# Performance work log

Measured on AMD Instinct MI355X. Metric: run time of the kernel, lower is better.

## Reference

```python
"""One inference step of a 2-layer hybrid streaming encoder trunk (chunk-causal, CHUNK = 64).

Layer 0 (even): two parallel head groups that share one combined input projection and one
output projection:
  A: HGRN2 gated linear recurrence with 4 heads, a 128x128 state per head and a lower-bounded forget gate.
  B: S5-style complex-diagonal state space, 32 groups of 16 channels, each group driving 64 complex
     states (ZOH), run with an associative scan, followed by a GLU.
Layer 1 (odd): stick-breaking attention with 8 heads of 128 (strictly causal, no positional encoding).
Every layer: x += mixer(rmsnorm(x)); x += sqrelu_mlp(rmsnorm(x)). A final rmsnorm follows.
16 learned meta tokens are prepended to the prompt streams (positions 0..15) and dropped from y_prompt.

Inputs:
  x_prompt (BATCH, SEQ, D_MODEL), x_sample (DEC_BATCH, DEC_SEQ, D_MODEL)
  state_hgrn (N_EVEN, DEC_BATCH, A_HEADS, A_DK, A_DV)
  state_ssm_re, state_ssm_im (N_EVEN, DEC_BATCH, S5_GROUPS, S5_STATE)
  cache_k, cache_v (N_ODD, DEC_BATCH, PAST_LEN, C_HEADS, C_HD)
  weights as built by setup_inputs()
Returns the tuple:
  y_prompt (BATCH, SEQ, D_MODEL), y_sample (DEC_BATCH, DEC_SEQ, D_MODEL),
  new_hgrn_prompt (N_EVEN, BATCH, A_HEADS, A_DK, A_DV), new_hgrn_sample (N_EVEN, DEC_BATCH, A_HEADS, A_DK, A_DV),
  new_ssm_re_prompt, new_ssm_im_prompt (N_EVEN, BATCH, S5_GROUPS, S5_STATE),
  new_ssm_re_sample, new_ssm_im_sample (N_EVEN, DEC_BATCH, S5_GROUPS, S5_STATE),
  new_k_prompt, new_v_prompt (N_ODD, BATCH, N_META + SEQ, C_HEADS, C_HD),
  new_k_sample, new_v_sample (N_ODD, DEC_BATCH, DEC_SEQ, C_HEADS, C_HD)
"""
import math
import jax
import jax.numpy as jnp
from jax import lax

D_MODEL = 1024
BATCH = 8
SEQ = 4096
DEPTH = 2
DEC_BATCH = 8
DEC_SEQ = 64
PAST_LEN = 1024

CHUNK = 64
N_META = 16
N_EVEN = (DEPTH + 1) // 2
N_ODD = DEPTH // 2
A_HEADS = 4
A_DK = 128
A_WIDTH = D_MODEL // 2
A_DV = A_WIDTH // A_HEADS
A_QK = A_HEADS * A_DK
B_WIDTH = D_MODEL - A_WIDTH
S5_GROUP = 16
S5_GROUPS = B_WIDTH // S5_GROUP
S5_STATE = 64
EVEN_IN = 2 * A_QK + 2 * A_WIDTH + B_WIDTH
C_HEADS = 8
C_HD = D_MODEL // C_HEADS
C_WIDTH = C_HEADS * C_HD
SB_BLOCK = 128
D_FF = 4 * D_MODEL
EPS = 1e-6
DT_MIN = 1e-3
DT_MAX = 1e-1


def rmsnorm(x, g):
    xf = x.astype(jnp.float32)
    r = lax.rsqrt(jnp.mean(xf * xf, axis=-1, keepdims=True) + EPS)
    return (xf * r * g.astype(jnp.float32)).astype(x.dtype)


def heads(a, n):
    b, t, w = a.shape
    return a.reshape(b, t, n, w // n).transpose(0, 2, 1, 3)


def sq_relu_mlp(h, w_up, w_down):
    return jnp.square(jax.nn.relu(h @ w_up)) @ w_down


def hgrn_chunk(S0, q, k, logf, iv):
    L = q.shape[2]
    b = jnp.cumsum(logf, axis=2)
    causal = jnp.tril(jnp.ones((L, L), dtype=bool))[:, :, None]
    diff = b[:, :, :, None, :] - b[:, :, None, :, :]
    dec = jnp.where(causal, jnp.exp(jnp.where(causal, diff, 0.0)), 0.0)
    att = jnp.einsum('bhtsd,bhtd,bhsd->bhts', dec, q, k)
    o = (jnp.einsum('bhts,bhsv->bhtv', att, iv)
         + jnp.einsum('bhtd,bhdv->bhtv', q * jnp.exp(b), S0))
    b_last = b[:, :, -1]
    S = (jnp.exp(b_last)[..., None] * S0
         + jnp.einsum('bhsd,bhsv->bhdv', k * jnp.exp(b_last[:, :, None] - b), iv))
    return S, o


def hgrn_recur(q, k, logf, iv, S0, n_lead):
    S, o_lead = hgrn_chunk(S0, q[:, :, :n_lead], k[:, :, :n_lead], logf[:, :, :n_lead], iv[:, :, :n_lead])
    bsz, nh, T, _ = q.shape
    rest = T - n_lead
    if rest == 0:
        return o_lead, S
    nc = rest // CHUNK

    def to_chunks(a):
        return a[:, :, n_lead:].reshape(bsz, nh, nc, CHUNK, a.shape[-1]).transpose(2, 0, 1, 3, 4)

    def step(S_c, xs):
        return hgrn_chunk(S_c, xs[0], xs[1], xs[2], xs[3])

    S, o_rest = lax.scan(step, S, (to_chunks(q), to_chunks(k), to_chunks(logf), to_chunks(iv)))
    o_rest = o_rest.transpose(1, 2, 0, 3, 4).reshape(bsz, nh, rest, iv.shape[-1])
    return jnp.concatenate([o_lead, o_rest], axis=2), S


def cplx_scan(a_re, a_im, b_re, b_im):
    def combine(e1, e2):
        a1r, a1i, b1r, b1i = e1
        a2r, a2i, b2r, b2i = e2
        return (a2r * a1r - a2i * a1i,
                a2r * a1i + a2i * a1r,
                a2r * b1r - a2i * b1i + b2r,
                a2r * b1i + a2i * b1r + b2i)
    _, _, x_re, x_im = lax.associative_scan(combine, (a_re, a_im, b_re, b_im), axis=0)
    return x_re, x_im


def s5_mix(u, a_re, a_im, log_dt, b_re, b_im, c_re, c_im, d_skip, x0_re, x0_im):
    bsz, T, _ = u.shape
    f32 = jnp.float32
    uf = u.astype(f32).reshape(bsz, T, S5_GROUPS, S5_GROUP)
    ar = a_re.astype(f32)
    ai = a_im.astype(f32)
    dt = jnp.exp(log_dt.astype(f32))[:, None]
    mag = jnp.exp(dt * ar)
    abar_re = mag * jnp.cos(dt * ai)
    abar_im = mag * jnp.sin(dt * ai)
    den = ar * ar + ai * ai
    zr = ((abar_re - 1.0) * ar + abar_im * ai) / den
    zi = (abar_im * ar - (abar_re - 1.0) * ai) / den
    br = b_re.astype(f32)
    bi = b_im.astype(f32)
    bbar_re = zr[..., None] * br - zi[..., None] * bi
    bbar_im = zr[..., None] * bi + zi[..., None] * br
    bu_re = jnp.einsum('btgp,gnp->btgn', uf, bbar_re)
    bu_im = jnp.einsum('btgp,gnp->btgn', uf, bbar_im)
    if x0_re is not None:
        x0r = x0_re.astype(f32)
        x0i = x0_im.astype(f32)
        bu_re = bu_re.at[:, 0].add(abar_re * x0r - abar_im * x0i)
        bu_im = bu_im.at[:, 0].add(abar_re * x0i + abar_im * x0r)
    a_seq_re = jnp.broadcast_to(abar_re, (T, S5_GROUPS, S5_STATE))
    a_seq_im = jnp.broadcast_to(abar_im, (T, S5_GROUPS, S5_STATE))
    xs_re, xs_im = jax.vmap(cplx_scan, in_axes=(None, None, 0, 0))(a_seq_re, a_seq_im, bu_re, bu_im)
    y = (jnp.einsum('btgn,gpn->btgp', xs_re, c_re.astype(f32))
         - jnp.einsum('btgn,gpn->btgp', xs_im, c_im.astype(f32))
         + d_skip.astype(f32) * uf)
    return y.reshape(bsz, T, B_WIDTH), xs_re[:, -1], xs_im[:, -1]


def even_mixer(h, S0, x0_re, x0_im, n_lead, w_in, lb, g_norm, a_re, a_im, log_dt,
               b_re, b_im, c_re, c_im, d_skip, w_glu, w_out):
    bsz, T, _ = h.shape
    f32 = jnp.float32
    p = h @ w_in
    q, zf, iv, g, u = jnp.split(p, [A_QK, 2 * A_QK, 2 * A_QK + A_WIDTH, 2 * A_QK + 2 * A_WIDTH], axis=-1)
    fgate = lb + (1.0 - lb) * jax.nn.sigmoid(zf.astype(f32))
    logf = jnp.log(fgate)
    kk = 1.0 - fgate
    o_a, S = hgrn_recur(heads(q.astype(f32), A_HEADS), heads(kk, A_HEADS), heads(logf, A_HEADS),
                        heads(iv.astype(f32), A_HEADS), S0.astype(f32), n_lead)
    o_a = rmsnorm(o_a.transpose(0, 2, 1, 3), g_norm).reshape(bsz, T, A_WIDTH)
    o_a = (o_a * jax.nn.silu(g.astype(f32))).astype(h.dtype)
    y, xr, xi = s5_mix(u, a_re, a_im, log_dt, b_re, b_im, c_re, c_im, d_skip, x0_re, x0_im)
    yg = jax.nn.gelu(y, approximate=False).astype(h.dtype)
    o_b = yg * jax.nn.sigmoid(yg @ w_glu)
    out = jnp.concatenate([o_a, o_b], axis=-1) @ w_out
    return out, S, xr, xi


def sb_attend(q, k, v, q_pos, k_pos):
    z = jnp.einsum('bqhd,bkhd->bhqk', q.astype(jnp.float32), k.astype(jnp.float32)) * (C_HD ** -0.5)
    mask = k_pos[None, :] < q_pos[:, None]
    log_b = jax.nn.log_sigmoid(z)
    log_1mb = jnp.where(mask, log_b - z, 0.0)
    later = lax.cumsum(log_1mb, axis=3, reverse=True) - log_1mb
    w = jnp.where(mask, jnp.exp(log_b + later), 0.0)
    return jnp.einsum('bhqk,bkhd->bqhd', w, v.astype(jnp.float32))


def sb_qkv(h, w_in):
    bsz, T, _ = h.shape
    q, k, v = jnp.split(h @ w_in, 3, axis=-1)
    shp = (bsz, T, C_HEADS, C_HD)
    return q.reshape(shp), k.reshape(shp), v.reshape(shp)


def sb_prompt(h, w_in, w_out):
    bsz, T, _ = h.shape
    q, k, v = sb_qkv(h, w_in)
    pos = jnp.arange(T)
    o_meta = sb_attend(q[:, :N_META], k[:, :N_META], v[:, :N_META], pos[:N_META], pos[:N_META])
    nb = (T - N_META) // SB_BLOCK
    qb = q[:, N_META:].reshape(bsz, nb, SB_BLOCK, C_HEADS, C_HD).transpose(1, 0, 2, 3, 4)
    pb = pos[N_META:].reshape(nb, SB_BLOCK)
    ob = lax.map(lambda a: sb_attend(a[0], k, v, a[1], pos), (qb, pb))
    ob = ob.transpose(1, 0, 2, 3, 4).reshape(bsz, T - N_META, C_HEADS, C_HD)
    o = jnp.concatenate([o_meta, ob], axis=1).reshape(bsz, T, C_WIDTH).astype(h.dtype)
    return o @ w_out, k, v


def sb_sample(h, ck, cv, w_in, w_out):
    bsz, T, _ = h.shape
    past = ck.shape[1]
    q, k, v = sb_qkv(h, w_in)
    k_all = jnp.concatenate([ck.astype(k.dtype), k], axis=1)
    v_all = jnp.concatenate([cv.astype(v.dtype), v], axis=1)
    k_pos = jnp.arange(past + T)
    q_pos = past + jnp.arange(T)
    o = sb_attend(q, k_all, v_all, q_pos, k_pos).reshape(bsz, T, C_WIDTH).astype(h.dtype)
    return o @ w_out, k, v


def setup_inputs(seed: int = 0) -> dict:
    key = jax.random.key(seed)
    ks = jax.random.split(key, 32)
    f32 = jnp.float32
    nrm = lambda k, shp, s: jax.random.normal(k, shp, f32) * s
    n_idx = jnp.arange(S5_STATE, dtype=f32)
    return {
        'x_prompt': nrm(ks[0], (BATCH, SEQ, D_MODEL), 1.0),
        'x_sample': nrm(ks[1], (DEC_BATCH, DEC_SEQ, D_MODEL), 1.0),
        'state_hgrn': nrm(ks[2], (N_EVEN, DEC_BATCH, A_HEADS, A_DK, A_DV), 0.5),
        'state_ssm_re': nrm(ks[3], (N_EVEN, DEC_BATCH, S5_GROUPS, S5_STATE), 0.1),
        'state_ssm_im': nrm(ks[4], (N_EVEN, DEC_BATCH, S5_GROUPS, S5_STATE), 0.1),
        'cache_k': nrm(ks[5], (N_ODD, DEC_BATCH, PAST_LEN, C_HEADS, C_HD), 1.0),
        'cache_v': nrm(ks[6], (N_ODD, DEC_BATCH, PAST_LEN, C_HEADS, C_HD), 1.0),
        'meta_tokens': nrm(ks[7], (N_META, D_MODEL), 1.0),
        'ln_mix': 1.0 + nrm(ks[8], (DEPTH, D_MODEL), 0.01),
        'ln_mlp': 1.0 + nrm(ks[9], (DEPTH, D_MODEL), 0.01),
        'ln_final': 1.0 + nrm(ks[10], (D_MODEL,), 0.01),
        'w_in_even': nrm(ks[11], (N_EVEN, D_MODEL, EVEN_IN), D_MODEL ** -0.5),
        'hgrn_lb': nrm(ks[12], (N_EVEN + 1, A_QK), 1.0),
        'hgrn_norm': 1.0 + nrm(ks[13], (N_EVEN, A_DV), 0.01),
        'ssm_a_re': -0.5 + nrm(ks[14], (N_EVEN, S5_GROUPS, S5_STATE), 0.01),
        'ssm_a_im': math.pi * n_idx + nrm(ks[15], (N_EVEN, S5_GROUPS, S5_STATE), 0.01),
        'ssm_log_dt': jax.random.uniform(ks[16], (N_EVEN, S5_GROUPS), f32, math.log(DT_MIN), math.log(DT_MAX)),
        'ssm_b_re': nrm(ks[17], (N_EVEN, S5_GROUPS, S5_STATE, S5_GROUP), (2 * S5_GROUP) ** -0.5),
        'ssm_b_im': nrm(ks[18], (N_EVEN, S5_GROUPS, S5_STATE, S5_GROUP), (2 * S5_GROUP) ** -0.5),
        'ssm_c_re': nrm(ks[19], (N_EVEN, S5_GROUPS, S5_GROUP, S5_STATE), S5_STATE ** -0.5),
        'ssm_c_im': nrm(ks[20], (N_EVEN, S5_GROUPS, S5_GROUP, S5_STATE), S5_STATE ** -0.5),
        'ssm_d': nrm(ks[21], (N_EVEN, S5_GROUPS, S5_GROUP), 1.0),
        'w_glu': nrm(ks[22], (N_EVEN, B_WIDTH, B_WIDTH), B_WIDTH ** -0.5),
        'w_out_even': nrm(ks[23], (N_EVEN, A_WIDTH + B_WIDTH, D_MODEL), (A_WIDTH + B_WIDTH) ** -0.5),
        'w_in_odd': nrm(ks[24], (N_ODD, D_MODEL, 3 * C_WIDTH), D_MODEL ** -0.5),
        'w_out_odd': nrm(ks[25], (N_ODD, C_WIDTH, D_MODEL), C_WIDTH ** -0.5),
        'w_up': nrm(ks[26], (DEPTH, D_MODEL, D_FF), D_MODEL ** -0.5),
        'w_down': nrm(ks[27], (DEPTH, D_FF, D_MODEL), D_FF ** -0.5),
    }


def reference(x_prompt, x_sample, state_hgrn, state_ssm_re, state_ssm_im, cache_k, cache_v,
              meta_tokens, ln_mix, ln_mlp, ln_final, w_in_even, hgrn_lb, hgrn_norm,
              ssm_a_re, ssm_a_im, ssm_log_dt, ssm_b_re, ssm_b_im, ssm_c_re, ssm_c_im, ssm_d,
              w_glu, w_out_even, w_in_odd, w_out_odd, w_up, w_down):
    bsz = x_prompt.shape[0]
    meta = jnp.broadcast_to(meta_tokens.astype(x_prompt.dtype)[None], (bsz, N_META, D_MODEL))
    xp = jnp.concatenate([meta, x_prompt], axis=1)
    xs = x_sample
    lb_all = jnp.cumsum(jax.nn.softmax(hgrn_lb.astype(jnp.float32), axis=0), axis=0)
    hg_p, hg_s, sr_p, si_p, sr_s, si_s, k_p, v_p, k_s, v_s = [], [], [], [], [], [], [], [], [], []
    for l in range(DEPTH):
        j = l // 2
        hp = rmsnorm(xp, ln_mix[l])
        hs = rmsnorm(xs, ln_mix[l])
        if l % 2 == 0:
            shared = (w_in_even[j], lb_all[j], hgrn_norm[j], ssm_a_re[j], ssm_a_im[j], ssm_log_dt[j],
                      ssm_b_re[j], ssm_b_im[j], ssm_c_re[j], ssm_c_im[j], ssm_d[j], w_glu[j], w_out_even[j])
            S0p = jnp.zeros((bsz, A_HEADS, A_DK, A_DV), jnp.float32)
            op, Sp, xr_p, xi_p = even_mixer(hp, S0p, None, None, N_META, *shared)
            os_, Ss, xr_s, xi_s = even_mixer(hs, state_hgrn[j], state_ssm_re[j], state_ssm_im[j],
                                             xs.shape[1], *shared)
            hg_p.append(Sp)
            hg_s.append(Ss)
            sr_p.append(xr_p)
            si_p.append(xi_p)
            sr_s.append(xr_s)
            si_s.append(xi_s)
        else:
            op, kp, vp = sb_prompt(hp, w_in_odd[j], w_out_odd[j])
            os_, ks_, vs_ = sb_sample(hs, cache_k[j], cache_v[j], w_in_odd[j], w_out_odd[j])
            k_p.append(kp)
            v_p.append(vp)
            k_s.append(ks_)
            v_s.append(vs_)
        xp = xp + op
        xs = xs + os_
        xp = xp + sq_relu_mlp(rmsnorm(xp, ln_mlp[l]), w_up[l], w_down[l])
        xs = xs + sq_relu_mlp(rmsnorm(xs, ln_mlp[l]), w_up[l], w_down[l])
    y_prompt = rmsnorm(xp[:, N_META:], ln_final)
    y_sample = rmsnorm(xs, ln_final)
    new_hgrn_prompt = jnp.stack(hg_p, 0)
    new_hgrn_sample = jnp.stack(hg_s, 0)
    new_ssm_re_prompt = jnp.stack(sr_p, 0)
    new_ssm_im_prompt = jnp.stack(si_p, 0)
    new_ssm_re_sample = jnp.stack(sr_s, 0)
    new_ssm_im_sample = jnp.stack(si_s, 0)
    new_k_prompt = jnp.stack(k_p, 0)
    new_v_prompt = jnp.stack(v_p, 0)
    new_k_sample = jnp.stack(k_s, 0)
    new_v_sample = jnp.stack(v_s, 0)
    return (y_prompt, y_sample, new_hgrn_prompt, new_hgrn_sample, new_ssm_re_prompt, new_ssm_im_prompt,
            new_ssm_re_sample, new_ssm_im_sample, new_k_prompt, new_v_prompt, new_k_sample, new_v_sample)
```

## Files before the change

### kernel.hip

```cpp
#include <hip/hip_runtime.h>
#include <hip/hip_cooperative_groups.h>
#include <cstdio>
#include <cstdint>
namespace cg = cooperative_groups;
namespace pg8 {
#define PG8_LAS __attribute__((address_space(3)))
typedef unsigned short bf16_t;
typedef short bf16x8 __attribute__((ext_vector_type(8)));
typedef float f32x4 __attribute__((ext_vector_type(4)));
typedef unsigned u32x4 __attribute__((ext_vector_type(4)));
constexpr int BM = 256, BK = 64, HALF = 128, HTB = HALF * BK * 2  , STAGE_BYTES = 8 * HTB, NXCD = 8, WGM = 8;

__host__ __device__ __forceinline__ int lds_byte(int r, int c) { const int st = (r >> 4) * 2 + (c >> 5), rr = r & 15, cc = c & 31, ob = rr * 64 + cc * 2; return st * 1024 + (ob ^ (((ob >> 9) & 1) << 5)); }
__host__ __device__ __forceinline__ void stage_rc(int b, int& R, int& C) { const int st = b / 1024, sb = b % 1024, swz = sb ^ (((sb >> 9) & 1) << 5); R = (st >> 1) * 16 + swz / 64; C = (st & 1) * 32 + (swz % 64) / 2; }
__host__ __device__ __forceinline__ int perm32(int rho) { const int n = rho >> 4, i = rho & 15; return 8 * (i >> 2) + 4 * n + (i & 3); }

struct Unit { int pm, pn, kb, nk, part; };
struct Gemm { const bf16_t* A; const bf16_t* Bt; int M, N, K; float* part; };

struct StaticOrder {
    int nM, nN, nwg, G, c;
    __host__ __device__ void init(int M, int N, int G_, int c_) { nM = M / BM; nN = N / BM; nwg = nM * nN; G = G_; c = c_; }
    __host__ __device__ void map(int L, Unit& u) const {
        int wgid = L; { const int q = nwg / NXCD, r = nwg % NXCD, xcd = wgid % NXCD, off = wgid / NXCD; wgid = (xcd < r ? xcd * (q + 1) : r * (q + 1) + (xcd - r) * q) + off; }
        const int nig = WGM * nN, gid = wgid / nig, fm = gid * WGM, gsz = (nM - fm) < WGM ? (nM - fm) : WGM;
        u.pm = fm + ((wgid % nig) % gsz); u.pn = (wgid % nig) / gsz; u.kb = 0; u.nk = 0; u.part = -1;
    }
    __host__ __device__ bool next(int i, Unit& u) const {
        const long L = (long)i * G + c; if (L >= nwg) return false;
        map((int)L, u); return true;
    }
    __device__ __forceinline__ void a_ready(const Unit&) const {}
    __device__ __forceinline__ void done(const Unit&) const {}
};
template <class Epi, class Sched>
__device__ __forceinline__ void gemm_phase(PG8_LAS unsigned char* lds, const Gemm g, const Sched& S, const Epi& E) {
    const int tid = threadIdx.x, wid = __builtin_amdgcn_readfirstlane(tid >> 6), lane = tid & 63, wr = wid >> 2, wc = wid & 3, fr = lane & 15, fq = lane >> 4;
    const int K = g.K, nt = K / BK;
    unsigned voffA[2], voffB[2];
#pragma unroll
    for (int i = 0; i < 2; ++i) { int R, C; stage_rc(tid * 16 + i * 8192, R, C); const int Rb = Epi::PERM ? ((R & ~31) + perm32(R & 31)) : R;
        voffA[i] = (unsigned)(R * K + C) * 2u; voffB[i] = (unsigned)(Rb * K + C) * 2u; }
    const size_t kstep = (size_t)(BK * 2);
    const size_t hstep = (size_t)HALF * K * 2;
    const size_t tstep = 2 * hstep;
    const unsigned ldsw = (unsigned)wid * 1024u;
    const int aoff = lds_byte(wr * 64 + fr, fq * 8), boff = lds_byte(wc * 32 + fr, fq * 8);
#define PG8_SA(b, h) (((b) * 2 + (h)) * HTB)
#define PG8_SB(b, h) ((4 + (b) * 2 + (h)) * HTB)
#define PG8_STAGE(bufoff, gbase, voff) do { _Pragma("unroll") for (int _i = 0; _i < 2; ++_i) \
        __builtin_amdgcn_global_load_lds((const unsigned*)((const char*)(gbase) + (voff)[_i]), (PG8_LAS unsigned*)(lds + (bufoff) + ldsw + _i * 8192), 16, 0, 0); } while (0)
#define PG8_LDA(dst, b, h) do { _Pragma("unroll") for (int m = 0; m < 4; ++m) _Pragma("unroll") for (int k = 0; k < 2; ++k) dst[m][k] = *(const PG8_LAS bf16x8*)(lds + PG8_SA(b, h) + aoff + m * 2048 + k * 1024); } while (0)
#define PG8_LDB(dst, b, h) do { _Pragma("unroll") for (int n = 0; n < 2; ++n) _Pragma("unroll") for (int k = 0; k < 2; ++k) dst[n][k] = *(const PG8_LAS bf16x8*)(lds + PG8_SB(b, h) + boff + n * 2048 + k * 1024); } while (0)
#define PG8_MMA(ai, bj, At, Bt) do { __builtin_amdgcn_s_setprio(1); _Pragma("unroll") for (int m = 0; m < 4; ++m) _Pragma("unroll") for (int n = 0; n < 2; ++n) _Pragma("unroll") for (int k = 0; k < 2; ++k) \
        acc[ai][bj][m][n] = __builtin_amdgcn_mfma_f32_16x16x32_bf16(Bt[n][k], At[m][k], acc[ai][bj][m][n], 0, 0, 0); __builtin_amdgcn_s_setprio(0); } while (0)
#define PG8_WAIT_V(n) asm volatile("s_waitcnt vmcnt(" #n ")" ::: "memory")
#define PG8_WAIT_L(n) asm volatile("s_waitcnt lgkmcnt(" #n ")" ::: "memory")
#define PG8_BAR __builtin_amdgcn_s_barrier()
#define PG8_SCHED __builtin_amdgcn_sched_barrier(0)
    Unit cur, nxt; int ui = 0;
    if (!S.next(0, cur)) return;
    f32x4 acc[2][2][4][2];
#pragma unroll
    for (int a = 0; a < 2; ++a)
#pragma unroll
        for (int b = 0; b < 2; ++b)
#pragma unroll
            for (int m = 0; m < 4; ++m)
#pragma unroll
                for (int n = 0; n < 2; ++n) acc[a][b][m][n] = (f32x4){0.f, 0.f, 0.f, 0.f};
    bf16x8 At[4][2], B0[2][2], B1[2][2];
    const char* cA = (const char*)g.A + (size_t)cur.pm * tstep + (size_t)cur.kb * kstep; const char* cB = (const char*)g.Bt + (size_t)cur.pn * tstep + (size_t)cur.kb * kstep;
    S.a_ready(cur);
    PG8_STAGE(PG8_SB(0, 0), cB, voffB); PG8_STAGE(PG8_SA(0, 0), cA, voffA); PG8_STAGE(PG8_SB(0, 1), cB + hstep, voffB); PG8_STAGE(PG8_SA(0, 1), cA + hstep, voffA);
    if (wr == 1) PG8_BAR;
    PG8_WAIT_V(4); PG8_BAR;
    PG8_STAGE(PG8_SB(1, 0), cB + kstep, voffB); PG8_STAGE(PG8_SA(1, 0), cA + kstep, voffA); PG8_STAGE(PG8_SB(1, 1), cB + hstep + kstep, voffB);
    PG8_WAIT_V(6); PG8_BAR;
    for (;;) {
        const bool has_next = S.next(ui + 1, nxt);
        const char* nA = has_next ? (const char*)g.A + (size_t)nxt.pm * tstep + (size_t)nxt.kb * kstep : cA; const char* nB = has_next ? (const char*)g.Bt + (size_t)nxt.pn * tstep + (size_t)nxt.kb * kstep : cB;
        const int cnk = cur.nk ? cur.nk : nt;
        for (int t = 0; t < cnk; t += 2) {
            const bool last = (t == cnk - 2);
            const char* a1 = cA + (size_t)(t + 1) * kstep;
            const char* a2 = last ? nA : cA + (size_t)(t + 2) * kstep; const char* b2 = last ? nB : cB + (size_t)(t + 2) * kstep;
            const char* a3 = a2 + kstep; const char* b3 = b2 + kstep;
            if (last && has_next) S.a_ready(nxt);
            PG8_LDB(B0, 0, 0); PG8_SCHED; PG8_LDA(At, 0, 0); PG8_STAGE(PG8_SA(1, 1), a1 + hstep, voffA);
            PG8_WAIT_L(8); PG8_BAR; PG8_WAIT_L(0); PG8_MMA(0, 0, At, B0); PG8_BAR; PG8_SCHED;
            PG8_LDB(B1, 0, 1); PG8_STAGE(PG8_SB(0, 0), b2, voffB);
            PG8_BAR; PG8_WAIT_L(0); PG8_MMA(0, 1, At, B1); PG8_BAR;
            PG8_LDA(At, 0, 1); PG8_STAGE(PG8_SA(0, 0), a2, voffA);
            PG8_BAR; PG8_WAIT_L(0); PG8_MMA(1, 0, At, B0); PG8_BAR; PG8_SCHED;
            PG8_STAGE(PG8_SB(0, 1), b2 + hstep, voffB);
            PG8_WAIT_V(6); PG8_BAR; PG8_MMA(1, 1, At, B1); PG8_BAR;
            PG8_LDB(B0, 1, 0); PG8_SCHED; PG8_LDA(At, 1, 0); PG8_STAGE(PG8_SA(0, 1), a2 + hstep, voffA);
            PG8_WAIT_L(8); PG8_BAR; PG8_WAIT_L(0); PG8_MMA(0, 0, At, B0); PG8_BAR; PG8_SCHED;
            PG8_LDB(B1, 1, 1); PG8_STAGE(PG8_SB(1, 0), b3, voffB);
            PG8_BAR; PG8_WAIT_L(0); PG8_MMA(0, 1, At, B1); PG8_BAR;
            PG8_LDA(At, 1, 1); PG8_STAGE(PG8_SA(1, 0), a3, voffA);
            PG8_BAR; PG8_WAIT_L(0); PG8_MMA(1, 0, At, B0); PG8_BAR; PG8_SCHED;
            PG8_STAGE(PG8_SB(1, 1), b3 + hstep, voffB);
            PG8_WAIT_V(6); PG8_BAR; PG8_MMA(1, 1, At, B1); PG8_BAR;
        }
        if constexpr (!Epi::AFTER_DRAIN) {
            if (cur.part < 0) E(acc, cur, wr, wc, fr, fq);
            else { f32x4* pp = (f32x4*)g.part + (size_t)cur.part * 32 * 512 + tid;
#pragma unroll
                for (int a = 0; a < 2; ++a)
#pragma unroll
                    for (int b = 0; b < 2; ++b)
#pragma unroll
                        for (int m = 0; m < 4; ++m)
#pragma unroll
                            for (int n = 0; n < 2; ++n) pp[(size_t)(((a * 2 + b) * 4 + m) * 2 + n) * 512] = acc[a][b][m][n]; }
            S.done(cur); }
        if (!has_next) break;
#pragma unroll
        for (int a = 0; a < 2; ++a)
#pragma unroll
            for (int b = 0; b < 2; ++b)
#pragma unroll
                for (int m = 0; m < 4; ++m)
#pragma unroll
                    for (int n = 0; n < 2; ++n) acc[a][b][m][n] = (f32x4){0.f, 0.f, 0.f, 0.f};
        cur = nxt; cA = nA; cB = nB; ++ui;
    }
    PG8_WAIT_V(0);
    if (wr == 0) PG8_BAR;
    PG8_BAR;
    if constexpr (Epi::AFTER_DRAIN) { E.fused(acc, cur, wr, wc, fr, fq, lds, wid, lane); S.done(cur); }
#undef PG8_SA
#undef PG8_SB
#undef PG8_STAGE
#undef PG8_LDA
#undef PG8_LDB
#undef PG8_MMA
#undef PG8_WAIT_V
#undef PG8_WAIT_L
#undef PG8_BAR
#undef PG8_SCHED
}
}
using pg8::bf16_t; using pg8::bf16x8; using pg8::f32x4; using pg8::Unit;
typedef float f32x16 __attribute__((ext_vector_type(16)));
typedef float f32x2v __attribute__((ext_vector_type(2)));
typedef unsigned u32x2 __attribute__((ext_vector_type(2)));
typedef unsigned u32x4v __attribute__((ext_vector_type(4)));
#define LAS __attribute__((address_space(3)))
#define DI __device__ __forceinline__

constexpr int DM = 1024, TP = 4112, NTP = 8 * TP  , NTS = 512, NT = NTP + NTS  , MP = 33536  ;
constexpr int NITEM_H = 2112;
constexpr int NCOL = NT / 16;
constexpr float EPSN = 1e-6f;
constexpr size_t O_YP = 0, O_YS = O_YP + (size_t)8 * 4096 * 1024, O_HGP = O_YS + 524288, O_HGS = O_HGP + 524288, O_SRP = O_HGS + 524288, O_SIP = O_SRP + 16384,
                 O_SRS = O_SIP + 16384, O_SIS = O_SRS + 16384, O_KP = O_SIS + 16384, O_VP = O_KP + (size_t)NTP * 1024, O_KS = O_VP + (size_t)NTP * 1024, O_VS = O_KS + 524288, O_END = O_VS + 524288;

struct Prm {
    const float *x_prompt, *x_sample, *state_hgrn, *ssm_re0, *ssm_im0, *cache_k, *cache_v, *meta, *ln_mix, *ln_mlp, *ln_final, *w_in_even, *hgrn_lb, *hgrn_norm,
        *a_re, *a_im, *log_dt, *b_re, *b_im, *c_re, *c_im, *ssm_d, *w_glu, *w_out_even, *w_in_odd, *w_out_odd, *w_up, *w_down;
    float* out;
    bf16_t *Wt1, *Wglu, *Wo0, *Wup0, *Wdn0, *Wqkv, *Wo1, *Wup1, *Wdn1;
    bf16_t* XB; float* SSQ; float* LB; float* KTAB; bf16_t* TG; bf16_t* HT; float* A16;
    bf16_t *Qh, *IV, *GS, *U; unsigned short* LOGF; bf16_t* UT; float* AL; float* XLOC; bf16_t* XPREV; bf16_t* YG; bf16_t* CAT;
    bf16_t* H;
    bf16_t *Q, *KP, *KS, *VTP, *VTS, *O; unsigned* BAR;
};

DI unsigned pk2(float lo, float hi) { unsigned r; asm volatile("v_cvt_pk_bf16_f32 %0, %1, %2" : "=v"(r) : "v"(lo), "v"(hi)); return r; }
DI float bflo(unsigned u) { return __uint_as_float(u << 16); }
DI float bfhi(unsigned u) { return __uint_as_float(u & 0xffff0000u); }
DI float bf2f(unsigned short b) { return __uint_as_float(((unsigned)b) << 16); }
DI unsigned short f2bf(float f) { return (unsigned short)(pk2(f, 0.f) & 0xffffu); }
DI unsigned pkh2(float lo, float hi) { union { _Float16 h[2]; unsigned u; } x; x.h[0] = (_Float16)lo; x.h[1] = (_Float16)hi; return x.u; }
DI float h2f(unsigned short h) { union { unsigned short s; _Float16 h; } x; x.s = h; return (float)x.h; }
DI float wave_sum(float v) {
#pragma unroll
    for (int o = 1; o < 64; o <<= 1) v += __shfl_xor(v, o);
    return v;
}
DI float fexp(float x) { return __expf(x); }
DI float sigm(float x) { return __builtin_amdgcn_rcpf(1.f + __expf(-x)); }
DI float row_rinv(const float* SSQ, int row) {
    const f32x4* s = (const f32x4*)(SSQ + (size_t)row * 16); f32x4 a = s[0] + s[1] + s[2] + s[3];
    return rsqrtf(((a.x + a.y) + (a.z + a.w)) * (1.f / 1024.f) + EPSN);
}
DI void rinv8(const float* SSQ, int row0, int fq, float (&r)[2][4]) {
    f32x4 v[2][4];
#pragma unroll
    for (int ai = 0; ai < 2; ++ai)
#pragma unroll
        for (int m = 0; m < 4; ++m) v[ai][m] = *(const f32x4*)(SSQ + (size_t)(row0 + ai * 128 + m * 16) * 16 + 4 * fq);
#pragma unroll
    for (int ai = 0; ai < 2; ++ai)
#pragma unroll
        for (int m = 0; m < 4; ++m) { float s = (v[ai][m].x + v[ai][m].y) + (v[ai][m].z + v[ai][m].w); s += __shfl_xor(s, 16); s += __shfl_xor(s, 32); r[ai][m] = rsqrtf(s * (1.f / 1024.f) + EPSN); }
}
#define LDS_WAIT() asm volatile("s_waitcnt lgkmcnt(0)" ::: "memory")

struct EpiIn0 {
    static constexpr bool PERM = false, AFTER_DRAIN = false;
    const float* SSQ; const float* LB; bf16_t *Qh, *IV, *GS, *U; unsigned short* LOGF;
    DI void operator()(const f32x4 (&acc)[2][2][4][2], const Unit& u, int wr, int wc, int fr, int fq) const {
        const int seg = u.pn >> 1, cb = (u.pn & 1) * 256 + wc * 32 + 4 * fq, row0 = u.pm * 256 + wr * 64 + fr;
        unsigned short* dst = seg == 0 ? Qh : seg == 1 ? LOGF : seg == 2 ? IV : seg == 3 ? GS : U;
        float rs[2][4]; rinv8(SSQ, row0, fq, rs);
        f32x4 lbv[2][2];
#pragma unroll
        for (int bj = 0; bj < 2; ++bj)
#pragma unroll
            for (int n = 0; n < 2; ++n) lbv[bj][n] = *(const f32x4*)(LB + cb + bj * 128 + n * 16);
#pragma unroll
        for (int ai = 0; ai < 2; ++ai)
#pragma unroll
            for (int m = 0; m < 4; ++m) { const int row = row0 + ai * 128 + m * 16; const float r = rs[ai][m];
#pragma unroll
                for (int bj = 0; bj < 2; ++bj)
#pragma unroll
                    for (int n = 0; n < 2; ++n) { const int cs = cb + bj * 128 + n * 16; f32x4 v = acc[ai][bj][m][n] * r; u32x2 o;
                        if (seg == 1) { const f32x4 lb = lbv[bj][n]; f32x4 f;
#pragma unroll
                            for (int e = 0; e < 4; ++e) f[e] = __logf(lb[e] + (1.f - lb[e]) * sigm(v[e]));
                            o.x = pkh2(f[0], f[1]); o.y = pkh2(f[2], f[3]); }
                        else { if (seg == 3) {
#pragma unroll
                                for (int e = 0; e < 4; ++e) v[e] = v[e] * sigm(v[e]); }
                            o.x = pk2(v[0], v[1]); o.y = pk2(v[2], v[3]); }
                        *(u32x2*)(dst + (size_t)row * 512 + cs) = o; } }
    }
};
struct EpiGlu {
    static constexpr bool PERM = false, AFTER_DRAIN = false;
    const bf16_t* YG; bf16_t* CAT;
    DI void operator()(const f32x4 (&acc)[2][2][4][2], const Unit& u, int wr, int wc, int fr, int fq) const {
        const int cb = u.pn * 256 + wc * 32 + 4 * fq, row0 = u.pm * 256 + wr * 64 + fr;
#pragma unroll
        for (int ai = 0; ai < 2; ++ai) {
            u32x2 y[4][2][2];
#pragma unroll
            for (int m = 0; m < 4; ++m)
#pragma unroll
                for (int bj = 0; bj < 2; ++bj)
#pragma unroll
                    for (int n = 0; n < 2; ++n) y[m][bj][n] = *(const u32x2*)(YG + (size_t)(row0 + ai * 128 + m * 16) * 512 + cb + bj * 128 + n * 16);
#pragma unroll
            for (int m = 0; m < 4; ++m) { const int row = row0 + ai * 128 + m * 16;
#pragma unroll
                for (int bj = 0; bj < 2; ++bj)
#pragma unroll
                    for (int n = 0; n < 2; ++n) { const int cs = cb + bj * 128 + n * 16; const f32x4 v = acc[ai][bj][m][n]; const u32x2 yy = y[m][bj][n]; u32x2 o;
                        o.x = pk2(bflo(yy.x) * sigm(v[0]), bfhi(yy.x) * sigm(v[1])); o.y = pk2(bflo(yy.y) * sigm(v[2]), bfhi(yy.y) * sigm(v[3]));
                        *(u32x2*)(CAT + (size_t)row * 1024 + 512 + cs) = o; } } }
    }
};
struct EpiRes {
    static constexpr bool PERM = false, AFTER_DRAIN = false;
    bf16_t* XB; float* SSQ;
    DI void row(const f32x4 (&a4)[2][2], const Unit& u, int ai, int m, int wr, int wc, int fr, int fq) const {
        const int cb = u.pn * 256 + wc * 32 + 4 * fq, row = u.pm * 256 + wr * 64 + fr + ai * 128 + m * 16; float ss = 0.f;
#pragma unroll
        for (int bj = 0; bj < 2; ++bj)
#pragma unroll
            for (int n = 0; n < 2; ++n) { const int cs = cb + bj * 128 + n * 16; const f32x4 v = a4[bj][n];
                u32x2* px = (u32x2*)(XB + (size_t)row * 1024 + cs); const u32x2 x = *px; u32x2 o;
                o.x = pk2(bflo(x.x) + v[0], bfhi(x.x) + v[1]); o.y = pk2(bflo(x.y) + v[2], bfhi(x.y) + v[3]); *px = o;
                const float a0 = bflo(o.x), a1 = bfhi(o.x), a2 = bflo(o.y), a3 = bfhi(o.y); ss += (a0 * a0 + a1 * a1) + (a2 * a2 + a3 * a3); }
        ss += __shfl_xor(ss, 16); ss += __shfl_xor(ss, 32);
        if (fq == 0) SSQ[(size_t)row * 16 + u.pn * 4 + wc] = ss;
    }
    DI void operator()(const f32x4 (&acc)[2][2][4][2], const Unit& u, int wr, int wc, int fr, int fq) const {
        const int cb = u.pn * 256 + wc * 32 + 4 * fq, row0 = u.pm * 256 + wr * 64 + fr;
#pragma unroll
        for (int ai = 0; ai < 2; ++ai) {
            u32x2 x[4][2][2];
#pragma unroll
            for (int m = 0; m < 4; ++m)
#pragma unroll
                for (int bj = 0; bj < 2; ++bj)
#pragma unroll
                    for (int n = 0; n < 2; ++n) x[m][bj][n] = *(const u32x2*)(XB + (size_t)(row0 + ai * 128 + m * 16) * 1024 + cb + bj * 128 + n * 16);
#pragma unroll
            for (int m = 0; m < 4; ++m) { const int row = row0 + ai * 128 + m * 16; float ss = 0.f;
#pragma unroll
                for (int bj = 0; bj < 2; ++bj)
#pragma unroll
                    for (int n = 0; n < 2; ++n) { const int cs = cb + bj * 128 + n * 16; const f32x4 v = acc[ai][bj][m][n]; const u32x2 xx = x[m][bj][n]; u32x2 o;
                        o.x = pk2(bflo(xx.x) + v[0], bfhi(xx.x) + v[1]); o.y = pk2(bflo(xx.y) + v[2], bfhi(xx.y) + v[3]); *(u32x2*)(XB + (size_t)row * 1024 + cs) = o;
                        const float a0 = bflo(o.x), a1 = bfhi(o.x), a2 = bflo(o.y), a3 = bfhi(o.y); ss += (a0 * a0 + a1 * a1) + (a2 * a2 + a3 * a3); }
                ss += __shfl_xor(ss, 16); ss += __shfl_xor(ss, 32);
                if (fq == 0) SSQ[(size_t)row * 16 + u.pn * 4 + wc] = ss; } }
    }
};
struct EpiUp {
    static constexpr bool PERM = false, AFTER_DRAIN = false;
    const float* SSQ; bf16_t* H;
    DI void operator()(const f32x4 (&acc)[2][2][4][2], const Unit& u, int wr, int wc, int fr, int fq) const {
        const int cb = u.pn * 256 + wc * 32 + 4 * fq, row0 = u.pm * 256 + wr * 64 + fr;
        float rs[2][4]; rinv8(SSQ, row0, fq, rs);
#pragma unroll
        for (int ai = 0; ai < 2; ++ai)
#pragma unroll
            for (int m = 0; m < 4; ++m) { const int row = row0 + ai * 128 + m * 16; const float r = rs[ai][m];
#pragma unroll
                for (int bj = 0; bj < 2; ++bj)
#pragma unroll
                    for (int n = 0; n < 2; ++n) { const int cs = cb + bj * 128 + n * 16; f32x4 v = acc[ai][bj][m][n] * r;
#pragma unroll
                        for (int e = 0; e < 4; ++e) { const float t = fmaxf(v[e], 0.f); v[e] = t * t; }
                        u32x2 o; o.x = pk2(v[0], v[1]); o.y = pk2(v[2], v[3]); *(u32x2*)(H + (size_t)row * 4096 + cs) = o; } }
    }
};
DI size_t kf_index(int seqh, int nkt, int key, int d) { return ((((size_t)seqh * nkt + (key >> 5)) * 8 + (d >> 4)) * 64 + ((key & 31) + 32 * ((d >> 3) & 1))) * 8 + (d & 7); }
DI size_t vf_index(int seqh, int nkt, int key, int d) { const int kk = key & 31;
    return ((((size_t)seqh * nkt + (key >> 5)) * 8 + (kk >> 4) * 4 + (d >> 5)) * 64 + ((d & 31) + 32 * ((kk >> 2) & 1))) * 8 + ((kk >> 3) & 1) * 4 + (kk & 3); }
struct EpiQkv {
    static constexpr bool PERM = false, AFTER_DRAIN = false;
    const float* SSQ; float* out; bf16_t *Q, *KP, *KS, *VTP, *VTS;
    DI void operator()(const f32x4 (&acc)[2][2][4][2], const Unit& u, int wr, int wc, int fr, int fq) const {
        const int third = u.pn >> 2, cb = (u.pn & 3) * 256 + wc * 32 + 4 * fq, row0 = u.pm * 256 + wr * 64 + fr;
        float rs[2][4]; rinv8(SSQ, row0, fq, rs);
#pragma unroll
        for (int ai = 0; ai < 2; ++ai)
#pragma unroll
            for (int m = 0; m < 4; ++m) { const int row = row0 + ai * 128 + m * 16; const float r = rs[ai][m];
                const bool smp = row >= NTP; const int s = row - NTP; const int b = smp ? (s >> 6) : row / TP, key = smp ? 1024 + (s & 63) : row - b * TP, nkt = smp ? 34 : 129;
#pragma unroll
                for (int bj = 0; bj < 2; ++bj)
#pragma unroll
                    for (int n = 0; n < 2; ++n) { const int cs = cb + bj * 128 + n * 16; const f32x4 v = acc[ai][bj][m][n] * r;
                        u32x2 o; o.x = pk2(v[0], v[1]); o.y = pk2(v[2], v[3]);
                        if (third == 0) { *(u32x2*)(Q + (size_t)row * 1024 + cs) = o; }
                        else if (row < NT) { const int h = cs >> 7, d = cs & 127;
                            if (third == 1) { *(f32x4*)(out + (smp ? O_KS + (size_t)s * 1024 : O_KP + (size_t)row * 1024) + cs) = v;
                                *(u32x2*)((smp ? KS : KP) + kf_index(b * 8 + h, nkt, key, d)) = o; }
                            else { *(f32x4*)(out + (smp ? O_VS + (size_t)s * 1024 : O_VP + (size_t)row * 1024) + cs) = v;
                                bf16_t* vt = (smp ? VTS : VTP) + vf_index(b * 8 + h, nkt, key, d);
                                vt[0] = (bf16_t)(o.x & 0xffffu); vt[8] = (bf16_t)(o.x >> 16); vt[16] = (bf16_t)(o.y & 0xffffu); vt[24] = (bf16_t)(o.y >> 16); } } } }
    }
};
struct EpiFin {
    static constexpr bool PERM = false, AFTER_DRAIN = false;
    const bf16_t* XB; float* SSQ; float* out;
    DI void row(const f32x4 (&a4)[2][2], const Unit& u, int ai, int m, int wr, int wc, int fr, int fq) const {
        const int cb = u.pn * 256 + wc * 32 + 4 * fq, row = u.pm * 256 + wr * 64 + fr + ai * 128 + m * 16; float ss = 0.f;
        const int b = row / TP, t = row - b * TP; const bool ok = row < NT && (row >= NTP || t >= 16);
        float* dst = out + (row >= NTP ? O_YS + (size_t)(row - NTP) * 1024 : O_YP + ((size_t)b * 4096 + (t - 16)) * 1024);
#pragma unroll
        for (int bj = 0; bj < 2; ++bj)
#pragma unroll
            for (int n = 0; n < 2; ++n) { const int cs = cb + bj * 128 + n * 16; f32x4 v = a4[bj][n];
                const u32x2 x = *(const u32x2*)(XB + (size_t)row * 1024 + cs);
                v[0] += bflo(x.x); v[1] += bfhi(x.x); v[2] += bflo(x.y); v[3] += bfhi(x.y);
                if (ok) *(f32x4*)(dst + cs) = v;
                ss += (v[0] * v[0] + v[1] * v[1]) + (v[2] * v[2] + v[3] * v[3]); }
        ss += __shfl_xor(ss, 16); ss += __shfl_xor(ss, 32);
        if (fq == 0) SSQ[(size_t)row * 16 + u.pn * 4 + wc] = ss;
    }
    DI void operator()(const f32x4 (&acc)[2][2][4][2], const Unit& u, int wr, int wc, int fr, int fq) const {
        const int cb = u.pn * 256 + wc * 32 + 4 * fq, row0 = u.pm * 256 + wr * 64 + fr;
#pragma unroll
        for (int ai = 0; ai < 2; ++ai) {
            u32x2 x[4][2][2];
#pragma unroll
            for (int m = 0; m < 4; ++m)
#pragma unroll
                for (int bj = 0; bj < 2; ++bj)
#pragma unroll
                    for (int n = 0; n < 2; ++n) x[m][bj][n] = *(const u32x2*)(XB + (size_t)(row0 + ai * 128 + m * 16) * 1024 + cb + bj * 128 + n * 16);
#pragma unroll
            for (int m = 0; m < 4; ++m) { const int row = row0 + ai * 128 + m * 16; float ss = 0.f;
                const int b = row / TP, t = row - b * TP; const bool ok = row < NT && (row >= NTP || t >= 16);
                float* dst = out + (row >= NTP ? O_YS + (size_t)(row - NTP) * 1024 : O_YP + ((size_t)b * 4096 + (t - 16)) * 1024);
#pragma unroll
                for (int bj = 0; bj < 2; ++bj)
#pragma unroll
                    for (int n = 0; n < 2; ++n) { const int cs = cb + bj * 128 + n * 16; f32x4 v = acc[ai][bj][m][n]; const u32x2 xx = x[m][bj][n];
                        v[0] += bflo(xx.x); v[1] += bfhi(xx.x); v[2] += bflo(xx.y); v[3] += bfhi(xx.y);
                        if (ok) *(f32x4*)(dst + cs) = v;
                        ss += (v[0] * v[0] + v[1] * v[1]) + (v[2] * v[2] + v[3] * v[3]); }
                ss += __shfl_xor(ss, 16); ss += __shfl_xor(ss, 32);
                if (fq == 0) SSQ[(size_t)row * 16 + u.pn * 4 + wc] = ss; } }
    }
};
template <class Epi> DI void run_gemm(LAS unsigned char* lds, const bf16_t* A, const bf16_t* Bt, int N, int K, const Epi& E) {
    pg8::Gemm g; g.A = A; g.Bt = Bt; g.M = MP; g.N = N; g.K = K; g.part = nullptr;
    pg8::StaticOrder S; S.init(MP, N, (int)gridDim.x, (int)blockIdx.x);
    pg8::gemm_phase<Epi, pg8::StaticOrder>(lds, g, S, E);
}
struct SplitOrder : pg8::StaticOrder {
    int nwhole, ntail, S, nks;
    DI void init2(int N, int K) { init(MP, N, (int)gridDim.x, (int)blockIdx.x); nwhole = nwg / G; ntail = nwg - nwhole * G; S = 0; nks = 0;
        if (ntail > 0) { int s = G / ntail; const int nkt = K / 64; while (s > 1 && (nkt % s != 0 || (nkt / s) < 4 || ((nkt / s) & 1))) --s; if (s > 1) { S = s; nks = nkt / s; } } }
    DI bool next(int i, Unit& u) const {
        if (S == 0) return pg8::StaticOrder::next(i, u);
        if (i < nwhole) { map(i * G + c, u); return true; }
        if (i == nwhole && c < ntail * S) { map(nwhole * G + c / S, u); u.kb = (c % S) * nks; u.nk = nks; u.part = c; return true; }
        return false;
    }
};
template <class Epi> DI void run_gemm_split(LAS unsigned char* lds, const bf16_t* A, const bf16_t* Bt, int N, int K, const Epi& E, float* part) {
    pg8::Gemm g; g.A = A; g.Bt = Bt; g.M = MP; g.N = N; g.K = K; g.part = part;
    SplitOrder S; S.init2(N, K);
    pg8::gemm_phase<Epi, SplitOrder>(lds, g, S, E);
}
template <class Epi> DI void gemm_fixup(int N, int K, const Epi& E, const float* part, int tid) {
    SplitOrder S; S.init2(N, K); if (S.S == 0) return;
    const int wid = tid >> 6, lane = tid & 63, wr = wid >> 2, wc = wid & 3, fr = lane & 15, fq = lane >> 4;
    for (int it = blockIdx.x; it < S.ntail * 8; it += gridDim.x) { const int j = it >> 3, ai = (it >> 2) & 1, m = it & 3; Unit u; S.map(S.nwhole * S.G + j, u);
        f32x4 a4[2][2];
#pragma unroll
        for (int b = 0; b < 2; ++b)
#pragma unroll
            for (int n = 0; n < 2; ++n) { const f32x4* pp = (const f32x4*)part + ((size_t)(j * S.S) * 32 + (((ai * 2 + b) * 4 + m) * 2 + n)) * 512 + tid;
                f32x4 v0 = {0.f, 0.f, 0.f, 0.f}, v1 = v0, v2 = v0, v3 = v0;
                for (int sl = 0; sl + 3 < S.S; sl += 4) { v0 += pp[(size_t)sl * 16384]; v1 += pp[(size_t)(sl + 1) * 16384]; v2 += pp[(size_t)(sl + 2) * 16384]; v3 += pp[(size_t)(sl + 3) * 16384]; }
                for (int sl = S.S & ~3; sl < S.S; ++sl) v0 += pp[(size_t)sl * 16384];
                a4[b][n] = (v0 + v1) + (v2 + v3); }
        E.row(a4, u, ai, m, wr, wc, fr, fq); }
}
DI void transpose_item(const float* W, int N, bf16_t* WT, size_t ldo, const float* sc, LAS float* scr, int item, int lane) {
    const int nblk = N / 32, kb = item / nblk, nb = item % nblk, k0 = 64 * kb, n0 = 32 * nb;
#pragma unroll 8
    for (int i = 0; i < 32; ++i) { const int kk = 2 * i + (lane >> 5); float w = W[(size_t)(k0 + kk) * N + n0 + (lane & 31)]; if (sc) w *= sc[k0 + kk]; scr[kk * 33 + (lane & 31)] = w; }
    LDS_WAIT();
    const int c = lane & 7;
#pragma unroll
    for (int j = 0; j < 4; ++j) { const int n = (lane >> 3) + 8 * j; const LAS float* s = scr + (8 * c) * 33 + n;
        u32x4v o; o.x = pk2(s[0 * 33], s[1 * 33]); o.y = pk2(s[2 * 33], s[3 * 33]); o.z = pk2(s[4 * 33], s[5 * 33]); o.w = pk2(s[6 * 33], s[7 * 33]);
        *(u32x4v*)(WT + (size_t)(n0 + n) * ldo + k0 + 8 * c) = o; }
    LDS_WAIT();
}
DI void s5_pow(const Prm& p, int g, int n, float k, float& re, float& im) {
    const float dt = __expf(p.log_dt[g]), ar = p.a_re[g * 64 + n], ai = p.a_im[g * 64 + n];
    const float mag = __expf(k * dt * ar); float rev = k * dt * ai * 0.15915494309189535f; rev -= rintf(rev);
    re = mag * __builtin_amdgcn_cosf(rev); im = mag * __builtin_amdgcn_sinf(rev);
}
DI void s5_bbar(const Prm& p, int g, int n, int pp, float& re, float& im) {
    const float ar = p.a_re[g * 64 + n], ai = p.a_im[g * 64 + n]; float abr, abi; s5_pow(p, g, n, 1.f, abr, abi);
    const float den = ar * ar + ai * ai, zr = ((abr - 1.f) * ar + abi * ai) / den, zi = (abi * ar - (abr - 1.f) * ai) / den;
    const float br = p.b_re[(g * 64 + n) * 16 + pp], bi = p.b_im[(g * 64 + n) * 16 + pp];
    re = zr * br - zi * bi; im = zr * bi + zi * br;
}
DI void phase_prologue(const Prm& p, LAS unsigned char* lds, int tid, int lane, int wave) {
    const int gw = blockIdx.x * 8 + wave, NGW = gridDim.x * 8, gtid = blockIdx.x * 512 + tid, GT = gridDim.x * 512;
    LAS float* scr = (LAS float*)(lds + wave * 16384);
    constexpr int I1 = 16 * 80, I2 = 8 * 16, I3 = 16 * 32, I4 = 16 * 128, I5 = 64 * 32, I6 = 16 * 96;
    constexpr int NITEMS = I1 + I2 + I3 + I4 + I5 + I6 + I3 + I4 + I5;
    for (int it = gw; it < NITEMS; it += NGW) {
        int r = it;
        if (r < I1) { transpose_item(p.w_in_even, 2560, p.Wt1, 1024, p.ln_mix, scr, r, lane); continue; } r -= I1;
        if (r < I2) { transpose_item(p.w_glu, 512, p.Wglu, 512, nullptr, scr, r, lane); continue; } r -= I2;
        if (r < I3) { transpose_item(p.w_out_even, 1024, p.Wo0, 1024, nullptr, scr, r, lane); continue; } r -= I3;
        if (r < I4) { transpose_item(p.w_up, 4096, p.Wup0, 1024, p.ln_mlp, scr, r, lane); continue; } r -= I4;
        if (r < I5) { transpose_item(p.w_down, 1024, p.Wdn0, 4096, nullptr, scr, r, lane); continue; } r -= I5;
        if (r < I6) { transpose_item(p.w_in_odd, 3072, p.Wqkv, 1024, p.ln_mix + 1024, scr, r, lane); continue; } r -= I6;
        if (r < I3) { transpose_item(p.w_out_odd, 1024, p.Wo1, 1024, nullptr, scr, r, lane); continue; } r -= I3;
        if (r < I4) { transpose_item(p.w_up + (size_t)1024 * 4096, 4096, p.Wup1, 1024, p.ln_mlp + 1024, scr, r, lane); continue; } r -= I4;
        transpose_item(p.w_down + (size_t)4096 * 1024, 1024, p.Wdn1, 4096, nullptr, scr, r, lane);
    }
    for (int row = gw; row < NT; row += NGW) {
        const float* src;
        if (row < NTP) { const int b = row / TP, t = row - b * TP; src = t < 16 ? p.meta + (size_t)t * 1024 : p.x_prompt + ((size_t)b * 4096 + (t - 16)) * 1024; }
        else src = p.x_sample + (size_t)(row - NTP) * 1024;
        float ss = 0.f;
#pragma unroll
        for (int j = 0; j < 4; ++j) { const f32x4 v = ((const f32x4*)src)[lane + 64 * j]; u32x2 o; o.x = pk2(v.x, v.y); o.y = pk2(v.z, v.w);
            const float a0 = bflo(o.x), a1 = bfhi(o.x), a2 = bflo(o.y), a3 = bfhi(o.y); ss += (a0 * a0 + a1 * a1) + (a2 * a2 + a3 * a3);
            ((u32x2*)(p.XB + (size_t)row * 1024))[lane + 64 * j] = o; }
        ss = wave_sum(ss);
        if (lane < 16) p.SSQ[(size_t)row * 16 + lane] = lane == 0 ? ss : 0.f;
    }
    if (gtid < 512) p.LB[gtid] = 1.f / (1.f + __expf(p.hgrn_lb[512 + gtid] - p.hgrn_lb[gtid]));
    __syncthreads();
    {
        LAS float* zr_ = (LAS float*)lds; LAS float* zi_ = zr_ + 64; LAS float* wr_ = zi_ + 64; LAS float* wi_ = wr_ + 64;
        LAS float* bbr = wi_ + 64; LAS float* bbi = bbr + 1024; LAS float* cwr = bbi + 1024; LAS float* cwi = cwr + 16 * 65;
        for (int pair = blockIdx.x; pair < 512; pair += gridDim.x) { const int g = pair >> 4, tau = pair & 15;
            if (tid < 64) { const int n = tid; const float ar = p.a_re[g * 64 + n], ai = p.a_im[g * 64 + n]; float abr, abi; s5_pow(p, g, n, 1.f, abr, abi);
                const float den = ar * ar + ai * ai; zr_[n] = ((abr - 1.f) * ar + abi * ai) / den; zi_[n] = (abi * ar - (abr - 1.f) * ai) / den;
                float a, b; s5_pow(p, g, n, (float)tau, a, b); wr_[n] = a; wi_[n] = b; }
            __syncthreads();
#pragma unroll
            for (int k = 0; k < 2; ++k) { const int e = tid + 512 * k;
                { const int n = e >> 4; const float br = p.b_re[g * 1024 + e], bi = p.b_im[g * 1024 + e]; bbr[e] = zr_[n] * br - zi_[n] * bi; bbi[e] = zr_[n] * bi + zi_[n] * br; }
                { const int pch = e >> 6, n = e & 63; const float cr = p.c_re[g * 1024 + e], ci = p.c_im[g * 1024 + e]; cwr[pch * 65 + n] = cr * wr_[n] - ci * wi_[n]; cwi[pch * 65 + n] = cr * wi_[n] + ci * wr_[n]; } }
            __syncthreads();
            if (tid < 256) { const int pch = tid >> 4, pp = tid & 15; float acc = 0.f;
#pragma unroll 8
                for (int n = 0; n < 64; ++n) acc += cwr[pch * 65 + n] * bbr[n * 16 + pp] - cwi[pch * 65 + n] * bbi[n * 16 + pp];
                if (tau == 0 && pch == pp) acc += p.ssm_d[g * 16 + pch];
                const bf16_t kv = f2bf(acc);
                p.TG[((g * 16 + tau) * 16 + pch) * 16 + pp] = kv; }
            __syncthreads(); }
    }
    for (int i = gtid; i < 32 * 256 * 64; i += GT) {
        const int g = i >> 14, t = (i >> 10) & 15, pch = (i >> 6) & 15, n = i & 63; float wr_, wi_; s5_pow(p, g, n, (float)(t + 1), wr_, wi_);
        const float cr = p.c_re[(g * 16 + pch) * 64 + n], ci = p.c_im[(g * 16 + pch) * 64 + n];
        *(unsigned*)(p.TG + 131072 + ((size_t)(g * 256 + t * 16 + pch)) * 128 + 2 * n) = pk2(cr * wr_ - ci * wi_, -(cr * wi_ + ci * wr_)); }
    for (int i = gtid; i < 32 * 64 * 256; i += GT) {
        const int g = i >> 14, n = (i >> 8) & 63, s = (i >> 4) & 15, pp = i & 15; float wr_, wi_, br_, bi_; s5_pow(p, g, n, (float)(15 - s), wr_, wi_); s5_bbar(p, g, n, pp, br_, bi_);
        p.HT[((size_t)(g * 128 + 2 * n)) * 256 + s * 16 + pp] = f2bf(wr_ * br_ - wi_ * bi_);
        p.HT[((size_t)(g * 128 + 2 * n + 1)) * 256 + s * 16 + pp] = f2bf(wr_ * bi_ + wi_ * br_); }
    if (gtid < 2048) { float wr_, wi_; s5_pow(p, gtid >> 6, gtid & 63, 16.f, wr_, wi_); p.A16[2 * gtid] = wr_; p.A16[2 * gtid + 1] = wi_; }
}

constexpr int HP = 136, TPI = 72;
constexpr int L_QT = 0, L_QH = 17408, L_KT = 34816, L_KTT = 52224, L_IVT = 70656, L_ATT = 89088, L_SUM = 98304, L_VEC = 100352, L_OB = 0  ;
struct HItem { int row0, L, h, bh; };
DI HItem hgrn_item(int item) {
    HItem it;
    if (item < 2080) { const int bh = item / 65, c = item - bh * 65, b = bh >> 2; it.h = bh & 3; it.bh = bh; it.L = c == 0 ? 16 : 64; it.row0 = b * TP + (c == 0 ? 0 : 16 + 64 * (c - 1)); }
    else { const int s = item - 2080, b = s >> 2; it.h = s & 3; it.bh = 32 + s; it.L = 64; it.row0 = NTP + b * 64; }
    return it;
}
template <bool FULL> DI void hgrn_loadraw(const Prm& p, const HItem& it, int tid, unsigned (&rl)[16], unsigned (&rv)[16], unsigned (&rq)[16]) {
    const int d = tid & 127, t0 = 16 * (tid >> 7), col = it.h * 128 + d;
#pragma unroll
    for (int j = 0; j < 16; ++j) { const int t = t0 + j; const bool valid = t < it.L; const size_t o = (size_t)(it.row0 + t) * 512 + col;
        rl[j] = valid ? (unsigned)p.LOGF[o] : 0u; rv[j] = valid ? (unsigned)p.IV[o] : 0u; if (FULL) rq[j] = valid ? (unsigned)p.Qh[o] : 0u; }
}
template <bool FULL> DI void hgrn_prep(const HItem& it, LAS unsigned char* lds, int tid, const unsigned (&rl)[16], const unsigned (&rv)[16], const unsigned (&rq)[16]) {
    const int d = tid & 127, tq = tid >> 7, t0 = 16 * tq;
    LAS float* sums = (LAS float*)(lds + L_SUM); LAS float* vec = (LAS float*)(lds + L_VEC);
    float cs[16], lf[16];
    float run = 0.f;
#pragma unroll
    for (int j = 0; j < 16; ++j) { lf[j] = h2f((unsigned short)rl[j]); run += lf[j]; cs[j] = run; }
    sums[tq * 128 + d] = run;
    { LAS u32x4v* dst = (LAS u32x4v*)(lds + L_IVT + (d * TPI + t0) * 2); u32x4v a, b;
        a.x = rv[0] | (rv[1] << 16); a.y = rv[2] | (rv[3] << 16); a.z = rv[4] | (rv[5] << 16); a.w = rv[6] | (rv[7] << 16);
        b.x = rv[8] | (rv[9] << 16); b.y = rv[10] | (rv[11] << 16); b.z = rv[12] | (rv[13] << 16); b.w = rv[14] | (rv[15] << 16); dst[0] = a; dst[1] = b; }
    __syncthreads();
    const float s0 = sums[d], s1 = sums[128 + d], s2 = sums[256 + d], s3 = sums[384 + d];
    const float off = tq == 0 ? 0.f : tq == 1 ? s0 : tq == 2 ? s0 + s1 : s0 + s1 + s2, r = s0 + s1, bL = r + s2 + s3;
    if (tq == 0) { vec[d] = r; vec[128 + d] = bL; }
    unsigned ktp[8]; float kprev = 0.f;
#pragma unroll
    for (int j = 0; j < 16; ++j) { const int t = t0 + j; const bool valid = t < it.L; const float b = off + cs[j];
        const float kt = valid ? (1.f - __expf(lf[j])) * __expf(r - b) : 0.f;
        if (j & 1) ktp[j >> 1] = pk2(kprev, kt); else kprev = kt;
        if (FULL) { const float qv = bf2f((unsigned short)rq[j]);
            *(LAS unsigned short*)(lds + L_KT + (t * HP + d) * 2) = f2bf(kt);
            *(LAS unsigned short*)(lds + L_QT + (t * HP + d) * 2) = f2bf(qv * __expf(b - r));
            *(LAS unsigned short*)(lds + L_QH + (t * HP + d) * 2) = f2bf(qv * __expf(b)); } }
    if (!FULL) { LAS u32x4v* dst = (LAS u32x4v*)(lds + L_KTT + (d * TPI + t0) * 2); u32x4v a, b; a.x = ktp[0]; a.y = ktp[1]; a.z = ktp[2]; a.w = ktp[3]; b.x = ktp[4]; b.y = ktp[5]; b.z = ktp[6]; b.w = ktp[7]; dst[0] = a; dst[1] = b; }
    __syncthreads();
}
#define MFMA16(a, b, c) __builtin_amdgcn_mfma_f32_16x16x32_bf16((a), (b), (c), 0, 0, 0)
#define MFMA32(a, b, c) __builtin_amdgcn_mfma_f32_32x32x16_bf16((a), (b), (c), 0, 0, 0)
DI void hgrn_b1_all(const Prm& p, LAS unsigned char* lds, int tid, int lane, int wave) {
    const int fr = lane & 15, fq = lane >> 4;
    int item = blockIdx.x; if (item >= NITEM_H) return;
    unsigned rl[16], rv[16], rq[16];
    hgrn_loadraw<false>(p, hgrn_item(item), tid, rl, rv, rq);
    while (item < NITEM_H) {
        const HItem it = hgrn_item(item);
        hgrn_prep<false>(it, lds, tid, rl, rv, rq);
        const int next = item + gridDim.x;
        if (next < NITEM_H) hgrn_loadraw<false>(p, hgrn_item(next), tid, rl, rv, rq);
        const LAS float* vec = (const LAS float*)(lds + L_VEC);
        bf16x8 a[2];
#pragma unroll
        for (int ks = 0; ks < 2; ++ks) a[ks] = *(const LAS bf16x8*)(lds + L_KTT + ((16 * wave + fr) * TPI + 32 * ks + 8 * fq) * 2);
        float e2[4];
#pragma unroll
        for (int j = 0; j < 4; ++j) { const int d = 16 * wave + 4 * fq + j; e2[j] = __expf(vec[128 + d] - vec[d]); }
#pragma unroll
        for (int vt = 0; vt < 8; ++vt) { f32x4 acc = {0.f, 0.f, 0.f, 0.f};
#pragma unroll
            for (int ks = 0; ks < 2; ++ks) { const bf16x8 b = *(const LAS bf16x8*)(lds + L_IVT + ((16 * vt + fr) * TPI + 32 * ks + 8 * fq) * 2); acc = MFMA16(a[ks], b, acc); }
            u32x2 o; o.x = pk2(acc[0] * e2[0], acc[1] * e2[1]); o.y = pk2(acc[2] * e2[2], acc[3] * e2[3]);
            *(u32x2*)(p.UT + (size_t)item * 16384 + (16 * vt + fr) * 128 + 16 * wave + 4 * fq) = o; }
        if (tid < 128) p.AL[(size_t)item * 128 + tid] = __expf(vec[128 + tid]);
        __syncthreads();
        item = next;
    }
}
DI void hgrn_b2(const Prm& p, int gtid, int GT) {
    for (int idx = gtid; idx < 64 * 4096; idx += GT) {
        const int bhx = idx >> 12, e = idx & 4095, v = e >> 5, d4 = (e & 31) * 4; const bool smp = bhx >= 32;
        const int item0 = smp ? 2080 + (bhx - 32) : bhx * 65, nch = smp ? 1 : 65;
        float S[4] = {0.f, 0.f, 0.f, 0.f};
        if (smp) {
#pragma unroll
            for (int j = 0; j < 4; ++j) S[j] = p.state_hgrn[((size_t)(bhx - 32) * 128 + d4 + j) * 128 + v]; }
        for (int c0 = 0; c0 < nch; c0 += 5) {
            u32x2 uu[5]; f32x4 al[5];
#pragma unroll
            for (int i = 0; i < 5; ++i) if (c0 + i < nch) { uu[i] = *(const u32x2*)(p.UT + (size_t)(item0 + c0 + i) * 16384 + v * 128 + d4); al[i] = *(const f32x4*)(p.AL + (size_t)(item0 + c0 + i) * 128 + d4); }
#pragma unroll
            for (int i = 0; i < 5; ++i) if (c0 + i < nch) { u32x2 o; o.x = pk2(S[0], S[1]); o.y = pk2(S[2], S[3]);
                *(u32x2*)(p.UT + (size_t)(item0 + c0 + i) * 16384 + v * 128 + d4) = o;
                S[0] = al[i][0] * S[0] + bflo(uu[i].x); S[1] = al[i][1] * S[1] + bfhi(uu[i].x); S[2] = al[i][2] * S[2] + bflo(uu[i].y); S[3] = al[i][3] * S[3] + bfhi(uu[i].y); } }
        float* dst = p.out + (smp ? O_HGS + (size_t)(bhx - 32) * 16384 : O_HGP + (size_t)bhx * 16384);
#pragma unroll
        for (int j = 0; j < 4; ++j) dst[(d4 + j) * 128 + v] = S[j];
    }
}
DI void hgrn_b3_all(const Prm& p, LAS unsigned char* lds, int tid, int lane, int wave) {
    const int fr = lane & 15, fq = lane >> 4;
    int item = blockIdx.x; if (item >= NITEM_H) return;
    unsigned rl[16], rv[16], rq[16];
    hgrn_loadraw<true>(p, hgrn_item(item), tid, rl, rv, rq);
    const int nt_ = tid >> 3, nsg = tid & 7;
    while (item < NITEM_H) {
        const HItem it = hgrn_item(item);
        bf16x8 sf[4][4];
#pragma unroll
        for (int i = 0; i < 4; ++i)
#pragma unroll
            for (int ks = 0; ks < 4; ++ks) sf[i][ks] = *(const bf16x8*)(p.UT + (size_t)item * 16384 + (16 * (4 * (wave >> 2) + i) + fr) * 128 + 32 * ks + 8 * fq);
        const size_t grow = (size_t)(it.row0 + (nt_ < it.L ? nt_ : 0)); const int gc0 = it.h * 128 + 16 * nsg;
        const u32x4v g0 = *(const u32x4v*)(p.GS + grow * 512 + gc0), g1 = *(const u32x4v*)(p.GS + grow * 512 + gc0 + 8);
        hgrn_prep<true>(it, lds, tid, rl, rv, rq);
        const int next = item + gridDim.x;
        if (next < NITEM_H) hgrn_loadraw<true>(p, hgrn_item(next), tid, rl, rv, rq);
        {
            const int tt = wave >> 1;
#pragma unroll
            for (int i = 0; i < 2; ++i) { const int st = 2 * (wave & 1) + i; f32x4 acc = {0.f, 0.f, 0.f, 0.f};
#pragma unroll
                for (int ks = 0; ks < 4; ++ks) { const bf16x8 a = *(const LAS bf16x8*)(lds + L_KT + ((16 * st + fr) * HP + 32 * ks + 8 * fq) * 2);
                    const bf16x8 b = *(const LAS bf16x8*)(lds + L_QT + ((16 * tt + fr) * HP + 32 * ks + 8 * fq) * 2); acc = MFMA16(a, b, acc); }
                const int t = 16 * tt + fr, s0 = 16 * st + 4 * fq;
                u32x2 o; o.x = pk2(s0 <= t ? acc[0] : 0.f, s0 + 1 <= t ? acc[1] : 0.f); o.y = pk2(s0 + 2 <= t ? acc[2] : 0.f, s0 + 3 <= t ? acc[3] : 0.f);
                *(LAS u32x2*)(lds + L_ATT + (t * TPI + s0) * 2) = o; }
        }
        __syncthreads();
        f32x4 oacc[4];
        {   const int tt = wave & 3;
            bf16x8 aa[2], aq[4];
#pragma unroll
            for (int ks = 0; ks < 2; ++ks) aa[ks] = *(const LAS bf16x8*)(lds + L_ATT + ((16 * tt + fr) * TPI + 32 * ks + 8 * fq) * 2);
#pragma unroll
            for (int ks = 0; ks < 4; ++ks) aq[ks] = *(const LAS bf16x8*)(lds + L_QH + ((16 * tt + fr) * HP + 32 * ks + 8 * fq) * 2);
#pragma unroll
            for (int i = 0; i < 4; ++i) { const int vt = 4 * (wave >> 2) + i; f32x4 acc = {0.f, 0.f, 0.f, 0.f};
#pragma unroll
                for (int ks = 0; ks < 2; ++ks) { const bf16x8 b = *(const LAS bf16x8*)(lds + L_IVT + ((16 * vt + fr) * TPI + 32 * ks + 8 * fq) * 2); acc = MFMA16(aa[ks], b, acc); }
#pragma unroll
                for (int ks = 0; ks < 4; ++ks) acc = MFMA16(aq[ks], sf[i][ks], acc);
                oacc[i] = acc; }
        }
        f32x4 gn[4];
#pragma unroll
        for (int j = 0; j < 4; ++j) gn[j] = ((const f32x4*)(p.hgrn_norm + 16 * nsg))[j];
        __syncthreads();
        {   const int tt = wave & 3; LAS float* ob = (LAS float*)(lds + L_OB);
#pragma unroll
            for (int i = 0; i < 4; ++i) { const int v = 16 * (4 * (wave >> 2) + i) + fr;
#pragma unroll
                for (int j = 0; j < 4; ++j) ob[(16 * tt + 4 * fq + j) * 132 + v] = oacc[i][j]; }
        }
        __syncthreads();
        {   const int t = nt_, sg = nsg; const LAS float* ob = (const LAS float*)(lds + L_OB) + t * 132 + 16 * sg;
            f32x4 x[4]; float ss = 0.f;
#pragma unroll
            for (int j = 0; j < 4; ++j) { x[j] = ((const LAS f32x4*)ob)[j]; ss += (x[j].x * x[j].x + x[j].y * x[j].y) + (x[j].z * x[j].z + x[j].w * x[j].w); }
            ss += __shfl_xor(ss, 1); ss += __shfl_xor(ss, 2); ss += __shfl_xor(ss, 4);
            const float rr = rsqrtf(ss * (1.f / 128.f) + EPSN);
            if (t < it.L) { const size_t row = it.row0 + t; const int c0 = it.h * 128 + 16 * sg;
                const f32x4 n0 = gn[0], n1 = gn[1], n2 = gn[2], n3 = gn[3];
                u32x4v o0, o1;
                o0.x = pk2(x[0].x * rr * n0.x * bflo(g0.x), x[0].y * rr * n0.y * bfhi(g0.x)); o0.y = pk2(x[0].z * rr * n0.z * bflo(g0.y), x[0].w * rr * n0.w * bfhi(g0.y));
                o0.z = pk2(x[1].x * rr * n1.x * bflo(g0.z), x[1].y * rr * n1.y * bfhi(g0.z)); o0.w = pk2(x[1].z * rr * n1.z * bflo(g0.w), x[1].w * rr * n1.w * bfhi(g0.w));
                o1.x = pk2(x[2].x * rr * n2.x * bflo(g1.x), x[2].y * rr * n2.y * bfhi(g1.x)); o1.y = pk2(x[2].z * rr * n2.z * bflo(g1.y), x[2].w * rr * n2.w * bfhi(g1.y));
                o1.z = pk2(x[3].x * rr * n3.x * bflo(g1.z), x[3].y * rr * n3.y * bfhi(g1.z)); o1.w = pk2(x[3].z * rr * n3.z * bflo(g1.w), x[3].w * rr * n3.w * bfhi(g1.w));
                *(u32x4v*)(p.CAT + row * 1024 + c0) = o0; *(u32x4v*)(p.CAT + row * 1024 + c0 + 8) = o1; }
        }
        __syncthreads();
        item = next;
    }
}
DI void s5_load_u(const Prm& p, int mt, int g, int lane, bf16x8 (&uf)[8]) {
    const int fr = lane & 15, fq = lane >> 4; int col = 16 * mt + fr; if (col >= NCOL) col = NCOL - 1;
#pragma unroll
    for (int ks = 0; ks < 8; ++ks) uf[ks] = *(const bf16x8*)(p.U + ((size_t)(16 * col + 2 * ks + (fq >> 1))) * 512 + 16 * g + 8 * (fq & 1));
}
DI void s5_b(const Prm& p, int gw, int NGW, int lane) {
    const int fr = lane & 15, fq = lane >> 4;
    for (int task = gw; task < 131 * 32; task += NGW) { const int mt = task >> 5, g = task & 31;
        bf16x8 uf[8]; s5_load_u(p, mt, g, lane, uf);
#pragma unroll
        for (int nt = 0; nt < 8; ++nt) { f32x4 acc = {0.f, 0.f, 0.f, 0.f};
#pragma unroll
            for (int ks = 0; ks < 8; ++ks) { const bf16x8 b = *(const bf16x8*)(p.HT + ((size_t)(g * 128 + 16 * nt + fr)) * 256 + 32 * ks + 8 * fq); acc = MFMA16(uf[ks], b, acc); }
#pragma unroll
            for (int j = 0; j < 4; ++j) { const int col = 16 * mt + 4 * fq + j; if (col < NCOL) p.XLOC[(size_t)col * 4096 + g * 128 + 16 * nt + fr] = acc[j]; } }
    }
}
DI void s5_c(const Prm& p, int gtid) {
    if (gtid >= 16 * 2048) return;
    const int seq = gtid >> 11, g = (gtid >> 6) & 31, n = gtid & 63; const bool smp = seq >= 8; const int b = seq & 7;
    const int col0 = smp ? 2056 + 4 * b : 257 * b, nch = smp ? 4 : 257;
    float xr = 0.f, xi = 0.f; if (smp) { xr = p.ssm_re0[(b * 32 + g) * 64 + n]; xi = p.ssm_im0[(b * 32 + g) * 64 + n]; }
    const float ar = p.A16[2 * (g * 64 + n)], ai = p.A16[2 * (g * 64 + n) + 1];
    const size_t base = (size_t)g * 128 + 2 * n;
    for (int c0 = 0; c0 < nch; c0 += 8) {
        f32x2v xl[8];
#pragma unroll
        for (int i = 0; i < 8; ++i) if (c0 + i < nch) xl[i] = *(const f32x2v*)(p.XLOC + (size_t)(col0 + c0 + i) * 4096 + base);
#pragma unroll
        for (int i = 0; i < 8; ++i) if (c0 + i < nch) { *(unsigned*)(p.XPREV + (size_t)(col0 + c0 + i) * 4096 + base) = pk2(xr, xi);
            const float nr = ar * xr - ai * xi + xl[i].x, ni = ar * xi + ai * xr + xl[i].y; xr = nr; xi = ni; } }
    const size_t o = (size_t)(b * 32 + g) * 64 + n;
    p.out[(smp ? O_SRS : O_SRP) + o] = xr; p.out[(smp ? O_SIS : O_SIP) + o] = xi;
}
DI f32x2v gelu_pk(f32x2v v) {
    const f32x2v av = __builtin_elementwise_abs(v), d = av * 0.2316418882f + 1.0f;
    f32x2v t; t.x = __builtin_amdgcn_rcpf(d.x); t.y = __builtin_amdgcn_rcpf(d.y);
    f32x2v q = t * 0.5307027145f + (-0.7265760135f); q = q * t + 0.7107068705f; q = q * t + (-0.142248368f); q = q * t + 0.127414796f; q = q * t;
    const f32x2v s = (v * v) * (-0.72134752044f);
    f32x2v e; e.x = __builtin_amdgcn_exp2f(s.x); e.y = __builtin_amdgcn_exp2f(s.y);
    const f32x2v m = v * (q * e), r = v - m;
    f32x2v o; o.x = v.x < 0.f ? m.x : r.x; o.y = v.y < 0.f ? m.y : r.y; return o;
}
DI void s5_d(const Prm& p, int gw, int NGW, int lane) {
    const int fr = lane & 15, fq = lane >> 4;
    for (int task = gw; task < 131 * 32; task += NGW) { const int mt = task >> 5, g = task & 31;
        bf16x8 uf[8], xf[4]; s5_load_u(p, mt, g, lane, uf);
        int colc = 16 * mt + fr; if (colc >= NCOL) colc = NCOL - 1;
#pragma unroll
        for (int ks = 0; ks < 4; ++ks) xf[ks] = *(const bf16x8*)(p.XPREV + (size_t)colc * 4096 + g * 128 + 32 * ks + 8 * fq);
        const bf16_t* tg = p.TG + ((size_t)(g * 256 + fr)) * 384 + 8 * fq;
        const bool ok = 16 * mt + fr < NCOL;
#pragma unroll
        for (int t = 0; t < 16; ++t) { f32x4 acc = {0.f, 0.f, 0.f, 0.f};
#pragma unroll
            for (int ks = 0; ks < 8; ++ks) if (ks <= (t >> 1)) { const bf16x8 a = *(const bf16x8*)(tg + (size_t)t * 16 * 384 + 32 * ks); acc = MFMA16(a, uf[ks], acc); }
#pragma unroll
            for (int ks = 0; ks < 4; ++ks) { const bf16x8 a = *(const bf16x8*)(tg + (size_t)t * 16 * 384 + 256 + 32 * ks); acc = MFMA16(a, xf[ks], acc); }
            const f32x2v y0 = gelu_pk((f32x2v){acc[0], acc[1]}), y1 = gelu_pk((f32x2v){acc[2], acc[3]});
            u32x2 o; o.x = pk2(y0.x, y0.y); o.y = pk2(y1.x, y1.y);
            if (ok) *(u32x2*)(p.YG + ((size_t)(16 * (16 * mt + fr) + t)) * 512 + 16 * g + 4 * fq) = o; }
    }
}

DI void s5_b_lds(const Prm& p, LAS unsigned char* lds, int tid, int lane, int wave) {
    const int fr = lane & 15, fq = lane >> 4;
    for (int gp = blockIdx.x; gp < 256; gp += gridDim.x) { const int g = gp & 31, part = gp >> 5;
        for (int i = tid; i < 128 * 32; i += 512) { const int row = i >> 5, ch = i & 31;
            *(LAS u32x4v*)(lds + row * 528 + ch * 16) = *(const u32x4v*)(p.HT + ((size_t)(g * 128 + row)) * 256 + ch * 8); }
        __syncthreads();
        for (int mt = part + 8 * wave; mt < 131; mt += 64) {
            bf16x8 uf[8]; s5_load_u(p, mt, g, lane, uf);
#pragma unroll 1
            for (int nt = 0; nt < 8; ++nt) { f32x4 acc = {0.f, 0.f, 0.f, 0.f};
#pragma unroll
                for (int ks = 0; ks < 8; ++ks) { const bf16x8 b = *(const LAS bf16x8*)(lds + (16 * nt + fr) * 528 + 64 * ks + 16 * fq); acc = MFMA16(uf[ks], b, acc); }
#pragma unroll
                for (int j = 0; j < 4; ++j) { const int col = 16 * mt + 4 * fq + j; if (col < NCOL) p.XLOC[(size_t)col * 4096 + g * 128 + 16 * nt + fr] = acc[j]; } }
        }
        __syncthreads(); }
}
DI void s5_d_lds(const Prm& p, LAS unsigned char* lds, int tid, int lane, int wave) {
    const int fr = lane & 15, fq = lane >> 4;
    for (int gp = blockIdx.x; gp < 256; gp += gridDim.x) { const int g = gp & 31, part = gp >> 5;
        { const int row = tid >> 1, hf = tid & 1;
            *(LAS u32x4v*)(lds + row * 48 + hf * 16) = *(const u32x4v*)(p.TG + ((size_t)(g * 256 + row)) * 16 + hf * 8); }
        for (int i = tid; i < 256 * 16; i += 512) { const int row = i >> 4, ch = i & 15;
            *(LAS u32x4v*)(lds + 12288 + row * 272 + ch * 16) = *(const u32x4v*)(p.TG + 131072 + ((size_t)(g * 256 + row)) * 128 + ch * 8); }
        __syncthreads();
        const int lb = fr * 48 + (fq & 1) * 16, hi = fq >> 1;
        for (int mt = part + 8 * wave; mt < 131; mt += 64) {
            bf16x8 uf[8], xf[4]; s5_load_u(p, mt, g, lane, uf);
            int colc = 16 * mt + fr; if (colc >= NCOL) colc = NCOL - 1;
#pragma unroll
            for (int ks = 0; ks < 4; ++ks) xf[ks] = *(const bf16x8*)(p.XPREV + (size_t)colc * 4096 + g * 128 + 32 * ks + 8 * fq);
            const bool ok = 16 * mt + fr < NCOL;
#pragma unroll 1
            for (int t = 0; t < 16; ++t) { f32x4 acc = {0.f, 0.f, 0.f, 0.f};
#pragma unroll
                for (int ks = 0; ks < 8; ++ks) if (ks <= (t >> 1)) {
                    const int tau = t - 2 * ks - hi;
                    union { bf16x8 v; u32x4v u; } a; a.v = *(const LAS bf16x8*)(lds + (tau < 0 ? 0 : tau) * 768 + lb);
                    if (tau < 0) a.u = (u32x4v){0u, 0u, 0u, 0u};
                    acc = MFMA16(a.v, uf[ks], acc); }
#pragma unroll
                for (int ks = 0; ks < 4; ++ks) { const bf16x8 a = *(const LAS bf16x8*)(lds + 12288 + (t * 16 + fr) * 272 + 64 * ks + 16 * fq); acc = MFMA16(a, xf[ks], acc); }
                const f32x2v y0 = gelu_pk((f32x2v){acc[0], acc[1]}), y1 = gelu_pk((f32x2v){acc[2], acc[3]});
                u32x2 o; o.x = pk2(y0.x, y0.y); o.y = pk2(y1.x, y1.y);
                if (ok) *(u32x2*)(p.YG + ((size_t)(16 * (16 * mt + fr) + t)) * 512 + 16 * g + 4 * fq) = o; }
        }
        __syncthreads(); }
}
DI void cache_convert(const Prm& p, int gtid, int GT) {
    for (size_t i = (size_t)gtid; i < (size_t)8 * 1024 * 256; i += (size_t)GT) {
        const size_t row = i >> 8; const int c4 = (int)(i & 255) * 4, b = (int)(row >> 10), pos = (int)(row & 1023), h = c4 >> 7, d = c4 & 127;
        const f32x4 k = *(const f32x4*)(p.cache_k + row * 1024 + c4); u32x2 o; o.x = pk2(k.x, k.y); o.y = pk2(k.z, k.w);
        *(u32x2*)(p.KS + kf_index(b * 8 + h, 34, pos, d)) = o;
        const f32x4 v = *(const f32x4*)(p.cache_v + row * 1024 + c4); bf16_t* vt = p.VTS + vf_index(b * 8 + h, 34, pos, d);
        vt[0] = f2bf(v.x); vt[8] = f2bf(v.y); vt[16] = f2bf(v.z); vt[24] = f2bf(v.w); }
}
DI void attn_phase(const Prm& p, int gw, int NGW, int lane) {
    const int q = lane & 31, half = lane >> 5;
    for (int it = gw; it < 8256 + 128; it += NGW) {
        bool smp; int b, h, qb;
        if (it < 8064) { smp = false; b = it / 1008; const int rem = it - b * 1008; h = rem / 126; qb = 3 + rem - h * 126; }
        else if (it < 8192) { const int s = it - 8064; smp = true; b = s >> 4; h = (s >> 1) & 7; qb = s & 1; }
        else { const int s = it - 8192; smp = false; b = s / 24; const int rem = s - b * 24; h = rem / 3; qb = rem - h * 3; }
        const size_t tbase = (size_t)(b * 8 + h) * (smp ? 34 : 129) * 4096 + lane * 8;
        const bf16_t* Kb = (smp ? p.KS : p.KP) + tbase; const bf16_t* Vb = (smp ? p.VTS : p.VTP) + tbase;
        const int qpos0 = (smp ? 1024 : 0) + 32 * qb, qrow0 = smp ? NTP + b * 64 + 32 * qb : b * TP + 32 * qb;
        const int qpos = qpos0 + q; const bool qvalid = smp || qpos < TP; const size_t qrow = qvalid ? qrow0 + q : qrow0;
        bf16x8 qf[8];
#pragma unroll
        for (int ks = 0; ks < 8; ++ks) qf[ks] = *(const bf16x8*)(p.Q + qrow * 1024 + h * 128 + 16 * ks + 8 * half);
        f32x16 o[4];
#pragma unroll
        for (int db = 0; db < 4; ++db)
#pragma unroll
            for (int e = 0; e < 16; ++e) o[db][e] = 0.f;
        float C = 1.f;
        for (int kt = (qpos0 + 30) >> 5; kt >= 0; --kt) {
            f32x16 s;
#pragma unroll
            for (int e = 0; e < 16; ++e) s[e] = 0.f;
            const bf16_t* kr = Kb + (size_t)kt * 4096; const bf16_t* vr = Vb + (size_t)kt * 4096;
            bf16x8 kf[8], vf[8];
#pragma unroll
            for (int ks = 0; ks < 8; ++ks) kf[ks] = *(const bf16x8*)(kr + ks * 512);
#pragma unroll
            for (int ks = 0; ks < 8; ++ks) vf[ks] = *(const bf16x8*)(vr + ks * 512);
#pragma unroll
            for (int ks = 0; ks < 8; ++ks) s = MFMA32(kf[ks], qf[ks], s);
            float pr[16], be[16], G[4], Gp[4];
#pragma unroll
            for (int i = 0; i < 4; ++i) {
#pragma unroll
                for (int j = 0; j < 4; ++j) { const int key = 32 * kt + 8 * i + 4 * half + j; const bool valid = key < qpos;
                    float z = s[4 * i + j] * 0.08838834764831845f; z = fminf(fmaxf(z, -80.f), 80.f);
                    const float e = __expf(z), pp = __builtin_amdgcn_rcpf(1.f + e); pr[4 * i + j] = valid ? pp : 1.f; be[4 * i + j] = valid ? e * pp : 0.f; }
                G[i] = (pr[4 * i] * pr[4 * i + 1]) * (pr[4 * i + 2] * pr[4 * i + 3]); }
#pragma unroll
            for (int i = 0; i < 4; ++i) Gp[i] = __shfl_xor(G[i], 32);
            float w[16]; float E1 = 1.f;
#pragma unroll
            for (int i = 3; i >= 0; --i) { const float Glo = half ? Gp[i] : G[i], Ghi = half ? G[i] : Gp[i];
                float suf = C * (half ? E1 : E1 * Ghi);
#pragma unroll
                for (int j = 3; j >= 0; --j) { w[4 * i + j] = be[4 * i + j] * suf; suf *= pr[4 * i + j]; }
                E1 *= Glo * Ghi; }
            C *= E1;
#pragma unroll
            for (int c = 0; c < 2; ++c) { union { bf16x8 v; unsigned u[4]; } wf;
#pragma unroll
                for (int e = 0; e < 4; ++e) wf.u[e] = pk2(w[8 * c + 2 * e], w[8 * c + 2 * e + 1]);
#pragma unroll
                for (int db = 0; db < 4; ++db) o[db] = MFMA32(vf[4 * c + db], wf.v, o[db]); }
            if (__all(C < 1e-24f)) break;
        }
        if (qvalid) {
#pragma unroll
            for (int db = 0; db < 4; ++db)
#pragma unroll
                for (int i = 0; i < 4; ++i) { u32x2 ov; ov.x = pk2(o[db][4 * i], o[db][4 * i + 1]); ov.y = pk2(o[db][4 * i + 2], o[db][4 * i + 3]);
                    *(u32x2*)(p.O + qrow * 1024 + h * 128 + 32 * db + 8 * i + 4 * half) = ov; } }
    }
}
DI void final_norm(const Prm& p, int gw, int NGW, int lane) {
    for (int r = gw; r < 32768 + 512; r += NGW) {
        int grow; float* dst;
        if (r < 32768) { const int b = r >> 12, t = r & 4095; grow = b * TP + 16 + t; dst = p.out + O_YP + (size_t)r * 1024; } else { grow = NTP + (r - 32768); dst = p.out + O_YS + (size_t)(r - 32768) * 1024; }
        const float rr = row_rinv(p.SSQ, grow);
#pragma unroll
        for (int j = 0; j < 4; ++j) { f32x4 v = ((f32x4*)dst)[lane + 64 * j]; const f32x4 g = ((const f32x4*)p.ln_final)[lane + 64 * j]; v = v * rr * g; ((f32x4*)dst)[lane + 64 * j] = v; }
    }
}

#define XB_TMO      128
#define XB_XCNT(j)  (256  + 64 * (j))
#define XB_XSUB(j)  (1280 + 64 * (j))
#define XB_XGEN(j)  (2304 + 64 * (j))
#define XB_TOP      3328
#define XB_TOPGEN   3392
#define XCD_BAR_WORDS 3456
#define XB_SPIN_CAP (1u << 18)
DI unsigned xb_ld(unsigned* p) { return __hip_atomic_load(p, __ATOMIC_RELAXED, __HIP_MEMORY_SCOPE_AGENT); }
DI unsigned xb_add(unsigned* p, unsigned v) { return __hip_atomic_fetch_add(p, v, __ATOMIC_RELAXED, __HIP_MEMORY_SCOPE_AGENT); }
DI unsigned xb_xcc_id() { return (unsigned)__builtin_amdgcn_s_getreg((3 << 11) | 20) & 0xFu; }
#define XB_SPIN(cond, bar) do { unsigned _sp = 0; while (cond) { __builtin_amdgcn_s_sleep(1); \
    if ((++_sp & 255u) == 0u) { if (xb_ld(&(bar)[XB_TMO])) break; if (_sp > XB_SPIN_CAP) { atomicAdd(&(bar)[XB_TMO], 1u); break; } } } } while (0)
struct XcdBarrier { unsigned* bar; unsigned x; volatile LAS unsigned* st; };
DI XcdBarrier xcd_barrier_post(unsigned* bar, volatile LAS unsigned* st) {
    XcdBarrier b; b.bar = bar; b.x = xb_xcc_id(); b.st = st;
    if (threadIdx.x == 0) (void)xb_add(&bar[XB_XCNT(b.x)], 1u);
    return b;
}
DI void xcd_barrier_complete(unsigned* bar, unsigned x, unsigned& nloc, unsigned& nx) {
    const unsigned G = gridDim.x * gridDim.y * gridDim.z;
    unsigned sum, cnt, mine, sp = 0u;
    for (;;) {
        sum = 0u; cnt = 0u; mine = 0u;
#pragma unroll
        for (unsigned j = 0; j < 16; ++j) { const unsigned c = xb_ld(&bar[XB_XCNT(j)]); sum += c; cnt += (c > 0u) ? 1u : 0u; mine = (j == x) ? c : mine; }
        if (sum == G) break;
        __builtin_amdgcn_s_sleep(1);
        if ((++sp & 255u) == 0u) { if (xb_ld(&bar[XB_TMO])) break; if (sp > XB_SPIN_CAP) { atomicAdd(&bar[XB_TMO], 1u); break; } }
    }
    nloc = mine > 0u ? mine : 1u; nx = cnt > 0u ? cnt : 1u;
}
DI void xcd_barrier(const XcdBarrier& b) {
    asm volatile("s_waitcnt vmcnt(0)" ::: "memory");
    __syncthreads();
    if (threadIdx.x == 0) {
        unsigned* bar = b.bar;
        __builtin_amdgcn_s_waitcnt(0);
        unsigned nloc = b.st[0], nx = b.st[1];
        if (nloc == 0u) { xcd_barrier_complete(bar, b.x, nloc, nx); b.st[0] = nloc; b.st[1] = nx; }
        const unsigned old = xb_add(&bar[XB_XSUB(b.x)], 1u);
        const unsigned gen = old / nloc;
        if (old + 1u == (gen + 1u) * nloc) {
            __builtin_amdgcn_fence(__ATOMIC_RELEASE, "agent");
            asm volatile("s_waitcnt vmcnt(0)" ::: "memory");
            const unsigned og = xb_add(&bar[XB_TOP], 1u);
            const unsigned tg = og / nx;
            if (og + 1u == (tg + 1u) * nx) xb_add(&bar[XB_TOPGEN], 1u);
            else XB_SPIN(xb_ld(&bar[XB_TOPGEN]) == tg, bar);
            __builtin_amdgcn_fence(__ATOMIC_ACQUIRE, "agent");
            xb_add(&bar[XB_XGEN(b.x)], 1u);
            asm volatile("s_waitcnt vmcnt(0)" ::: "memory");
        } else {
            XB_SPIN(xb_ld(&bar[XB_XGEN(b.x)]) == gen, bar);
            __builtin_amdgcn_fence(__ATOMIC_ACQUIRE, "agent");
            asm volatile("s_waitcnt vmcnt(0)" ::: "memory");
        }
    }
    __syncthreads();
}
constexpr int LDS_BYTES = 131072 + 256;
__global__ void __launch_bounds__(512, 2) fwd_megakernel(Prm p) {
    extern __shared__ __attribute__((aligned(16))) unsigned char shm[];
    LAS unsigned char* lds = (LAS unsigned char*)shm;
    cg::grid_group grid = cg::this_grid();
    const int tid = threadIdx.x, lane = tid & 63, wave = __builtin_amdgcn_readfirstlane(tid >> 6);
    const int gw = blockIdx.x * 8 + wave, NGW = gridDim.x * 8, gtid = blockIdx.x * 512 + tid, GT = gridDim.x * 512;
    volatile LAS unsigned* xst = (volatile LAS unsigned*)(lds + 131072);
    if (tid == 0) { xst[0] = 0u; xst[1] = 0u; }
    __syncthreads();
    const XcdBarrier xb = xcd_barrier_post(p.BAR, xst);
    phase_prologue(p, lds, tid, lane, wave);
    grid.sync();
    { EpiIn0 E; E.SSQ = p.SSQ; E.LB = p.LB; E.Qh = p.Qh; E.IV = p.IV; E.GS = p.GS; E.U = p.U; E.LOGF = p.LOGF; run_gemm(lds, p.XB, p.Wt1, 2560, 1024, E); }
    xcd_barrier(xb);
    hgrn_b1_all(p, lds, tid, lane, wave);
    s5_b_lds(p, lds, tid, lane, wave);
    xcd_barrier(xb);
    hgrn_b2(p, gtid, GT);
    s5_c(p, gtid);
    xcd_barrier(xb);
    hgrn_b3_all(p, lds, tid, lane, wave);
    s5_d_lds(p, lds, tid, lane, wave);
    xcd_barrier(xb);
    { EpiGlu E; E.YG = p.YG; E.CAT = p.CAT; run_gemm(lds, p.YG, p.Wglu, 512, 512, E); }
    xcd_barrier(xb);
    { EpiRes E; E.XB = p.XB; E.SSQ = p.SSQ; run_gemm_split(lds, p.CAT, p.Wo0, 1024, 1024, E, (float*)p.H); xcd_barrier(xb); gemm_fixup(1024, 1024, E, (const float*)p.H, tid); }
    xcd_barrier(xb);
    { EpiUp E; E.SSQ = p.SSQ; E.H = p.H; run_gemm(lds, p.XB, p.Wup0, 4096, 1024, E); }
    xcd_barrier(xb);
    { EpiRes E; E.XB = p.XB; E.SSQ = p.SSQ; run_gemm_split(lds, p.H, p.Wdn0, 1024, 4096, E, (float*)p.CAT); xcd_barrier(xb); gemm_fixup(1024, 4096, E, (const float*)p.CAT, tid); }
    xcd_barrier(xb);
    { EpiQkv E; E.SSQ = p.SSQ; E.out = p.out; E.Q = p.Q; E.KP = p.KP; E.KS = p.KS; E.VTP = p.VTP; E.VTS = p.VTS; run_gemm(lds, p.XB, p.Wqkv, 3072, 1024, E); }
    if (gridDim.x > 36) { if (blockIdx.x >= 36) cache_convert(p, (blockIdx.x - 36) * 512 + tid, (gridDim.x - 36) * 512); } else cache_convert(p, gtid, GT);
    xcd_barrier(xb);
    attn_phase(p, gw, NGW, lane);
    xcd_barrier(xb);
    { EpiRes E; E.XB = p.XB; E.SSQ = p.SSQ; run_gemm_split(lds, p.O, p.Wo1, 1024, 1024, E, (float*)p.H); xcd_barrier(xb); gemm_fixup(1024, 1024, E, (const float*)p.H, tid); }
    xcd_barrier(xb);
    { EpiUp E; E.SSQ = p.SSQ; E.H = p.H; run_gemm(lds, p.XB, p.Wup1, 4096, 1024, E); }
    xcd_barrier(xb);
    { EpiFin E; E.XB = p.XB; E.SSQ = p.SSQ; E.out = p.out; run_gemm_split(lds, p.H, p.Wdn1, 1024, 4096, E, (float*)p.CAT); xcd_barrier(xb); gemm_fixup(1024, 4096, E, (const float*)p.CAT, tid); }
    xcd_barrier(xb);
    final_norm(p, gw, NGW, lane);
}

extern "C" void kernel_launch(void* const* d_in, const int* in_sizes, int n_in, void* d_out, int out_size, void* d_ws, size_t ws_size, hipStream_t stream) {
    static int grid_blocks = 0;
    if (grid_blocks == 0) {
        int dev = 0, cus = 0, per_cu = 0;
        hipGetDevice(&dev); hipDeviceGetAttribute(&cus, hipDeviceAttributeMultiprocessorCount, dev);
        if (hipFuncSetAttribute((const void*)fwd_megakernel, hipFuncAttributeMaxDynamicSharedMemorySize, LDS_BYTES) != hipSuccess) fprintf(stderr, "kernel_launch: hipFuncSetAttribute failed\n");
        if (hipOccupancyMaxActiveBlocksPerMultiprocessor(&per_cu, (const void*)fwd_megakernel, 512, LDS_BYTES) != hipSuccess || per_cu < 1) { fprintf(stderr, "kernel_launch: occupancy query says %d\n", per_cu); per_cu = 1; }
        (void)hipGetLastError();
        grid_blocks = cus > 0 ? cus : 256;
    }
    Prm p{};
    const float* const* in = (const float* const*)d_in;
    p.x_prompt = in[0]; p.x_sample = in[1]; p.state_hgrn = in[2]; p.ssm_re0 = in[3]; p.ssm_im0 = in[4]; p.cache_k = in[5]; p.cache_v = in[6]; p.meta = in[7]; p.ln_mix = in[8]; p.ln_mlp = in[9];
    p.ln_final = in[10]; p.w_in_even = in[11]; p.hgrn_lb = in[12]; p.hgrn_norm = in[13]; p.a_re = in[14]; p.a_im = in[15]; p.log_dt = in[16]; p.b_re = in[17]; p.b_im = in[18]; p.c_re = in[19];
    p.c_im = in[20]; p.ssm_d = in[21]; p.w_glu = in[22]; p.w_out_even = in[23]; p.w_in_odd = in[24]; p.w_out_odd = in[25]; p.w_up = in[26]; p.w_down = in[27];
    p.out = (float*)d_out;
    unsigned char* ws = (unsigned char*)d_ws; size_t off = 0;
    auto take = [&](size_t bytes) { unsigned char* r = ws + off; off += (bytes + 255) & ~(size_t)255; return r; };
    p.Wt1 = (bf16_t*)take((size_t)2560 * 1024 * 2); p.Wglu = (bf16_t*)take((size_t)512 * 512 * 2); p.Wo0 = (bf16_t*)take((size_t)1024 * 1024 * 2); p.Wup0 = (bf16_t*)take((size_t)4096 * 1024 * 2);
    p.Wdn0 = (bf16_t*)take((size_t)4096 * 1024 * 2); p.Wqkv = (bf16_t*)take((size_t)3072 * 1024 * 2); p.Wo1 = (bf16_t*)take((size_t)1024 * 1024 * 2); p.Wup1 = (bf16_t*)take((size_t)4096 * 1024 * 2);
    p.Wdn1 = (bf16_t*)take((size_t)4096 * 1024 * 2);
    p.XB = (bf16_t*)take((size_t)MP * 1024 * 2); p.SSQ = (float*)take((size_t)MP * 16 * 4); p.LB = (float*)take(2048); p.KTAB = (float*)take((size_t)32 * 16 * 256 * 4);
    p.TG = (bf16_t*)take((size_t)32 * 256 * 384 * 2); p.HT = (bf16_t*)take((size_t)32 * 128 * 256 * 2); p.A16 = (float*)take(32 * 64 * 2 * 4); p.BAR = (unsigned*)take(XCD_BAR_WORDS * 4);
    const size_t S0 = off; constexpr size_t SZ512 = (size_t)MP * 512 * 2;
    p.Qh = (bf16_t*)take(SZ512); p.LOGF = (unsigned short*)take(SZ512); p.IV = (bf16_t*)take(SZ512); p.GS = (bf16_t*)take(SZ512); p.U = (bf16_t*)take(SZ512);
    p.UT = (bf16_t*)take((size_t)NITEM_H * 16384 * 2); p.AL = (float*)take((size_t)NITEM_H * 128 * 4);
    p.XLOC = (float*)take(SZ512); p.YG = (bf16_t*)p.XLOC;
    p.XPREV = (bf16_t*)take((size_t)NCOL * 4096 * 2); p.CAT = (bf16_t*)take((size_t)MP * 1024 * 2);
    size_t end = off;
    off = S0; p.H = (bf16_t*)take((size_t)MP * 4096 * 2); if (off > end) end = off;
    off = S0; p.Q = (bf16_t*)take((size_t)MP * 1024 * 2); p.KP = (bf16_t*)take((size_t)64 * 129 * 4096 * 2); p.KS = (bf16_t*)take((size_t)64 * 34 * 4096 * 2);
    p.VTP = (bf16_t*)take((size_t)64 * 129 * 4096 * 2); p.VTS = (bf16_t*)take((size_t)64 * 34 * 4096 * 2); p.O = (bf16_t*)take((size_t)MP * 1024 * 2); if (off > end) end = off;
    if (end > ws_size || n_in != 28 || (size_t)out_size != O_END) { fprintf(stderr, "kernel_launch: workspace/shape mismatch: need %zu have %zu, n_in %d, out %d\n", end, ws_size, n_in, out_size); return; }
    (void)hipMemsetAsync(p.BAR, 0, XCD_BAR_WORDS * 4, stream);
    void* args[] = {&p};
    hipError_t e = hipLaunchCooperativeKernel((const void*)fwd_megakernel, dim3(grid_blocks), dim3(512), args, LDS_BYTES, stream);
    if (e != hipSuccess) fprintf(stderr, "cooperative launch failed: %s (grid %d)\n", hipGetErrorString(e), grid_blocks);
}
```

Before: 2.522 ms.

## Precompute per-row RMS scales and prefetch them before GEMM epilogues

Adds a RINV buffer of per-row inverse RMS values. It is written in the prologue and by a new rinv_pass after each split-K fixup. The RMS-norm-fused GEMM epilogues (in-proj, up, qkv) now load these scales during the last K iteration rather than reducing 16 SSQ partials inside the epilogue, with a fallback to the old path for rows flagged as tail. Separately, the HGRN state-pass and S5 scan loops are restructured into templated fixed-size batches so loads are issued without per-element bounds checks. The cost is an extra pass and buffer plus added register pressure in the GEMM main loop.

```diff
diff --git a/kernel.hip b/kernel.hip
--- a/kernel.hip
+++ b/kernel.hip
@@ -58,7 +58,7 @@
 #define PG8_WAIT_L(n) asm volatile("s_waitcnt lgkmcnt(" #n ")" ::: "memory")
 #define PG8_BAR __builtin_amdgcn_s_barrier()
 #define PG8_SCHED __builtin_amdgcn_sched_barrier(0)
-    Unit cur, nxt; int ui = 0;
+    Unit cur, nxt; int ui = 0; typename Epi::Pre pre;
     if (!S.next(0, cur)) return;
     f32x4 acc[2][2][4][2];
 #pragma unroll
@@ -87,6 +87,7 @@
             const char* a2 = last ? nA : cA + (size_t)(t + 2) * kstep; const char* b2 = last ? nB : cB + (size_t)(t + 2) * kstep;
             const char* a3 = a2 + kstep; const char* b3 = b2 + kstep;
             if (last && has_next) S.a_ready(nxt);
+            if (last) E.prefetch(pre, cur, wr, fr);
             PG8_LDB(B0, 0, 0); PG8_SCHED; PG8_LDA(At, 0, 0); PG8_STAGE(PG8_SA(1, 1), a1 + hstep, voffA);
             PG8_WAIT_L(8); PG8_BAR; PG8_WAIT_L(0); PG8_MMA(0, 0, At, B0); PG8_BAR; PG8_SCHED;
             PG8_LDB(B1, 0, 1); PG8_STAGE(PG8_SB(0, 0), b2, voffB);
@@ -105,7 +106,7 @@
             PG8_WAIT_V(6); PG8_BAR; PG8_MMA(1, 1, At, B1); PG8_BAR;
         }
         if constexpr (!Epi::AFTER_DRAIN) {
-            if (cur.part < 0) E(acc, cur, wr, wc, fr, fq);
+            if (cur.part < 0) E(acc, cur, wr, wc, fr, fq, pre);
             else { f32x4* pp = (f32x4*)g.part + (size_t)cur.part * 32 * 512 + tid;
 #pragma unroll
                 for (int a = 0; a < 2; ++a)
@@ -163,7 +164,7 @@
         *a_re, *a_im, *log_dt, *b_re, *b_im, *c_re, *c_im, *ssm_d, *w_glu, *w_out_even, *w_in_odd, *w_out_odd, *w_up, *w_down;
     float* out;
     bf16_t *Wt1, *Wglu, *Wo0, *Wup0, *Wdn0, *Wqkv, *Wo1, *Wup1, *Wdn1;
-    bf16_t* XB; float* SSQ; float* LB; float* KTAB; bf16_t* TG; bf16_t* HT; float* A16;
+    bf16_t* XB; float* SSQ; float* RINV; float* LB; float* KTAB; bf16_t* TG; bf16_t* HT; float* A16;
     bf16_t *Qh, *IV, *GS, *U; unsigned short* LOGF; bf16_t* UT; float* AL; float* XLOC; bf16_t* XPREV; bf16_t* YG; bf16_t* CAT;
     bf16_t* H;
     bf16_t *Q, *KP, *KS, *VTP, *VTS, *O; unsigned* BAR;
@@ -201,12 +202,26 @@
 #define LDS_WAIT() asm volatile("s_waitcnt lgkmcnt(0)" ::: "memory")
 
 struct EpiIn0 {
+    struct Pre { float r[2][4]; };
+    DI void prefetch(Pre& pre, const Unit& u, int wr, int fr) const { const int row0 = u.pm * 256 + wr * 64 + fr;
+#pragma unroll
+        for (int ai = 0; ai < 2; ++ai)
+#pragma unroll
+            for (int m = 0; m < 4; ++m) pre.r[ai][m] = RINV[row0 + ai * 128 + m * 16]; }
+    DI void scales(const Pre& pre, int row0, int fq, float (&rs)[2][4]) const {
+        if (pre.r[0][0] > 0.f) {
+#pragma unroll
+            for (int ai = 0; ai < 2; ++ai)
+#pragma unroll
+                for (int m = 0; m < 4; ++m) rs[ai][m] = pre.r[ai][m]; }
+        else rinv8(SSQ, row0, fq, rs);
+    }
     static constexpr bool PERM = false, AFTER_DRAIN = false;
-    const float* SSQ; const float* LB; bf16_t *Qh, *IV, *GS, *U; unsigned short* LOGF;
-    DI void operator()(const f32x4 (&acc)[2][2][4][2], const Unit& u, int wr, int wc, int fr, int fq) const {
+    const float* SSQ; const float* RINV; const float* LB; bf16_t *Qh, *IV, *GS, *U; unsigned short* LOGF;
+    DI void operator()(const f32x4 (&acc)[2][2][4][2], const Unit& u, int wr, int wc, int fr, int fq, const Pre& pre) const {
         const int seg = u.pn >> 1, cb = (u.pn & 1) * 256 + wc * 32 + 4 * fq, row0 = u.pm * 256 + wr * 64 + fr;
         unsigned short* dst = seg == 0 ? Qh : seg == 1 ? LOGF : seg == 2 ? IV : seg == 3 ? GS : U;
-        float rs[2][4]; rinv8(SSQ, row0, fq, rs);
+        float rs[2][4]; scales(pre, row0, fq, rs);
         f32x4 lbv[2][2];
 #pragma unroll
         for (int bj = 0; bj < 2; ++bj)
@@ -232,9 +247,10 @@
     }
 };
 struct EpiGlu {
+    struct Pre {}; DI void prefetch(Pre&, const Unit&, int, int) const {}
     static constexpr bool PERM = false, AFTER_DRAIN = false;
     const bf16_t* YG; bf16_t* CAT;
-    DI void operator()(const f32x4 (&acc)[2][2][4][2], const Unit& u, int wr, int wc, int fr, int fq) const {
+    DI void operator()(const f32x4 (&acc)[2][2][4][2], const Unit& u, int wr, int wc, int fr, int fq, const Pre& pre) const {
         const int cb = u.pn * 256 + wc * 32 + 4 * fq, row0 = u.pm * 256 + wr * 64 + fr;
 #pragma unroll
         for (int ai = 0; ai < 2; ++ai) {
@@ -256,6 +272,7 @@
     }
 };
 struct EpiRes {
+    struct Pre {}; DI void prefetch(Pre&, const Unit&, int, int) const {}
     static constexpr bool PERM = false, AFTER_DRAIN = false;
     bf16_t* XB; float* SSQ;
     DI void row(const f32x4 (&a4)[2][2], const Unit& u, int ai, int m, int wr, int wc, int fr, int fq) const {
@@ -270,7 +287,7 @@
         ss += __shfl_xor(ss, 16); ss += __shfl_xor(ss, 32);
         if (fq == 0) SSQ[(size_t)row * 16 + u.pn * 4 + wc] = ss;
     }
-    DI void operator()(const f32x4 (&acc)[2][2][4][2], const Unit& u, int wr, int wc, int fr, int fq) const {
+    DI void operator()(const f32x4 (&acc)[2][2][4][2], const Unit& u, int wr, int wc, int fr, int fq, const Pre& pre) const {
         const int cb = u.pn * 256 + wc * 32 + 4 * fq, row0 = u.pm * 256 + wr * 64 + fr;
 #pragma unroll
         for (int ai = 0; ai < 2; ++ai) {
@@ -294,11 +311,25 @@
     }
 };
 struct EpiUp {
+    struct Pre { float r[2][4]; };
+    DI void prefetch(Pre& pre, const Unit& u, int wr, int fr) const { const int row0 = u.pm * 256 + wr * 64 + fr;
+#pragma unroll
+        for (int ai = 0; ai < 2; ++ai)
+#pragma unroll
+            for (int m = 0; m < 4; ++m) pre.r[ai][m] = RINV[row0 + ai * 128 + m * 16]; }
+    DI void scales(const Pre& pre, int row0, int fq, float (&rs)[2][4]) const {
+        if (pre.r[0][0] > 0.f) {
+#pragma unroll
+            for (int ai = 0; ai < 2; ++ai)
+#pragma unroll
+                for (int m = 0; m < 4; ++m) rs[ai][m] = pre.r[ai][m]; }
+        else rinv8(SSQ, row0, fq, rs);
+    }
     static constexpr bool PERM = false, AFTER_DRAIN = false;
-    const float* SSQ; bf16_t* H;
-    DI void operator()(const f32x4 (&acc)[2][2][4][2], const Unit& u, int wr, int wc, int fr, int fq) const {
+    const float* SSQ; const float* RINV; bf16_t* H;
+    DI void operator()(const f32x4 (&acc)[2][2][4][2], const Unit& u, int wr, int wc, int fr, int fq, const Pre& pre) const {
         const int cb = u.pn * 256 + wc * 32 + 4 * fq, row0 = u.pm * 256 + wr * 64 + fr;
-        float rs[2][4]; rinv8(SSQ, row0, fq, rs);
+        float rs[2][4]; scales(pre, row0, fq, rs);
 #pragma unroll
         for (int ai = 0; ai < 2; ++ai)
 #pragma unroll
@@ -316,11 +347,25 @@
 DI size_t vf_index(int seqh, int nkt, int key, int d) { const int kk = key & 31;
     return ((((size_t)seqh * nkt + (key >> 5)) * 8 + (kk >> 4) * 4 + (d >> 5)) * 64 + ((d & 31) + 32 * ((kk >> 2) & 1))) * 8 + ((kk >> 3) & 1) * 4 + (kk & 3); }
 struct EpiQkv {
+    struct Pre { float r[2][4]; };
+    DI void prefetch(Pre& pre, const Unit& u, int wr, int fr) const { const int row0 = u.pm * 256 + wr * 64 + fr;
+#pragma unroll
+        for (int ai = 0; ai < 2; ++ai)
+#pragma unroll
+            for (int m = 0; m < 4; ++m) pre.r[ai][m] = RINV[row0 + ai * 128 + m * 16]; }
+    DI void scales(const Pre& pre, int row0, int fq, float (&rs)[2][4]) const {
+        if (pre.r[0][0] > 0.f) {
+#pragma unroll
+            for (int ai = 0; ai < 2; ++ai)
+#pragma unroll
+                for (int m = 0; m < 4; ++m) rs[ai][m] = pre.r[ai][m]; }
+        else rinv8(SSQ, row0, fq, rs);
+    }
     static constexpr bool PERM = false, AFTER_DRAIN = false;
-    const float* SSQ; float* out; bf16_t *Q, *KP, *KS, *VTP, *VTS;
-    DI void operator()(const f32x4 (&acc)[2][2][4][2], const Unit& u, int wr, int wc, int fr, int fq) const {
+    const float* SSQ; const float* RINV; float* out; bf16_t *Q, *KP, *KS, *VTP, *VTS;
+    DI void operator()(const f32x4 (&acc)[2][2][4][2], const Unit& u, int wr, int wc, int fr, int fq, const Pre& pre) const {
         const int third = u.pn >> 2, cb = (u.pn & 3) * 256 + wc * 32 + 4 * fq, row0 = u.pm * 256 + wr * 64 + fr;
-        float rs[2][4]; rinv8(SSQ, row0, fq, rs);
+        float rs[2][4]; scales(pre, row0, fq, rs);
 #pragma unroll
         for (int ai = 0; ai < 2; ++ai)
 #pragma unroll
@@ -341,6 +386,7 @@
     }
 };
 struct EpiFin {
+    struct Pre {}; DI void prefetch(Pre&, const Unit&, int, int) const {}
     static constexpr bool PERM = false, AFTER_DRAIN = false;
     const bf16_t* XB; float* SSQ; float* out;
     DI void row(const f32x4 (&a4)[2][2], const Unit& u, int ai, int m, int wr, int wc, int fr, int fq) const {
@@ -358,7 +404,7 @@
         ss += __shfl_xor(ss, 16); ss += __shfl_xor(ss, 32);
         if (fq == 0) SSQ[(size_t)row * 16 + u.pn * 4 + wc] = ss;
     }
-    DI void operator()(const f32x4 (&acc)[2][2][4][2], const Unit& u, int wr, int wc, int fr, int fq) const {
+    DI void operator()(const f32x4 (&acc)[2][2][4][2], const Unit& u, int wr, int wc, int fr, int fq, const Pre& pre) const {
         const int cb = u.pn * 256 + wc * 32 + 4 * fq, row0 = u.pm * 256 + wr * 64 + fr;
 #pragma unroll
         for (int ai = 0; ai < 2; ++ai) {
@@ -419,6 +465,17 @@
                 for (int sl = S.S & ~3; sl < S.S; ++sl) v0 += pp[(size_t)sl * 16384];
                 a4[b][n] = (v0 + v1) + (v2 + v3); }
         E.row(a4, u, ai, m, wr, wc, fr, fq); }
+}
+DI void rinv_pass(const Prm& p, int K, int tid) {
+    SplitOrder S; S.init2(1024, K);
+    for (int pm = blockIdx.x; pm < MP / 256; pm += gridDim.x) {
+        bool tail = false;
+        if (S.S) for (int j = 0; j < S.ntail; ++j) { Unit u; S.map(S.nwhole * S.G + j, u); tail = tail || (u.pm == pm); }
+        if (tid < 256) { const int row = pm * 256 + tid; float v = -1.f;
+            if (!tail) { const f32x4* q = (const f32x4*)(p.SSQ + (size_t)row * 16); const f32x4 a = q[0] + q[1] + q[2] + q[3]; v = rsqrtf(((a.x + a.y) + (a.z + a.w)) * (1.f / 1024.f) + EPSN); }
+            if (row >= NT) v = 1.f;
+            p.RINV[row] = v; }
+    }
 }
 DI void transpose_item(const float* W, int N, bf16_t* WT, size_t ldo, const float* sc, LAS float* scr, int item, int lane) {
     const int nblk = N / 32, kb = item / nblk, nb = item % nblk, k0 = 64 * kb, n0 = 32 * nb;
@@ -471,7 +528,9 @@
             ((u32x2*)(p.XB + (size_t)row * 1024))[lane + 64 * j] = o; }
         ss = wave_sum(ss);
         if (lane < 16) p.SSQ[(size_t)row * 16 + lane] = lane == 0 ? ss : 0.f;
-    }
+        if (lane == 0) p.RINV[row] = rsqrtf(ss * (1.f / 1024.f) + EPSN);
+    }
+    if (gtid < MP - NT) p.RINV[NT + gtid] = 1.f;
     if (gtid < 512) p.LB[gtid] = 1.f / (1.f + __expf(p.hgrn_lb[512 + gtid] - p.hgrn_lb[gtid]));
     __syncthreads();
     {
@@ -578,22 +637,24 @@
         item = next;
     }
 }
+template <int NB> DI void hgrn_b2_steps(const Prm& p, int item, int v, int d4, float (&S)[4]) {
+    u32x2 uu[NB]; f32x4 al[NB];
+#pragma unroll
+    for (int i = 0; i < NB; ++i) { uu[i] = *(const u32x2*)(p.UT + (size_t)(item + i) * 16384 + v * 128 + d4); al[i] = *(const f32x4*)(p.AL + (size_t)(item + i) * 128 + d4); }
+#pragma unroll
+    for (int i = 0; i < NB; ++i) { u32x2 o; o.x = pk2(S[0], S[1]); o.y = pk2(S[2], S[3]);
+        *(u32x2*)(p.UT + (size_t)(item + i) * 16384 + v * 128 + d4) = o;
+        S[0] = al[i][0] * S[0] + bflo(uu[i].x); S[1] = al[i][1] * S[1] + bfhi(uu[i].x); S[2] = al[i][2] * S[2] + bflo(uu[i].y); S[3] = al[i][3] * S[3] + bfhi(uu[i].y); }
+}
 DI void hgrn_b2(const Prm& p, int gtid, int GT) {
     for (int idx = gtid; idx < 64 * 4096; idx += GT) {
         const int bhx = idx >> 12, e = idx & 4095, v = e >> 5, d4 = (e & 31) * 4; const bool smp = bhx >= 32;
-        const int item0 = smp ? 2080 + (bhx - 32) : bhx * 65, nch = smp ? 1 : 65;
         float S[4] = {0.f, 0.f, 0.f, 0.f};
         if (smp) {
 #pragma unroll
-            for (int j = 0; j < 4; ++j) S[j] = p.state_hgrn[((size_t)(bhx - 32) * 128 + d4 + j) * 128 + v]; }
-        for (int c0 = 0; c0 < nch; c0 += 5) {
-            u32x2 uu[5]; f32x4 al[5];
-#pragma unroll
-            for (int i = 0; i < 5; ++i) if (c0 + i < nch) { uu[i] = *(const u32x2*)(p.UT + (size_t)(item0 + c0 + i) * 16384 + v * 128 + d4); al[i] = *(const f32x4*)(p.AL + (size_t)(item0 + c0 + i) * 128 + d4); }
-#pragma unroll
-            for (int i = 0; i < 5; ++i) if (c0 + i < nch) { u32x2 o; o.x = pk2(S[0], S[1]); o.y = pk2(S[2], S[3]);
-                *(u32x2*)(p.UT + (size_t)(item0 + c0 + i) * 16384 + v * 128 + d4) = o;
-                S[0] = al[i][0] * S[0] + bflo(uu[i].x); S[1] = al[i][1] * S[1] + bfhi(uu[i].x); S[2] = al[i][2] * S[2] + bflo(uu[i].y); S[3] = al[i][3] * S[3] + bfhi(uu[i].y); } }
+            for (int j = 0; j < 4; ++j) S[j] = p.state_hgrn[((size_t)(bhx - 32) * 128 + d4 + j) * 128 + v];
+            hgrn_b2_steps<1>(p, 2080 + (bhx - 32), v, d4, S); }
+        else { for (int c0 = 0; c0 < 65; c0 += 13) hgrn_b2_steps<13>(p, bhx * 65 + c0, v, d4, S); }
         float* dst = p.out + (smp ? O_HGS + (size_t)(bhx - 32) * 16384 : O_HGP + (size_t)bhx * 16384);
 #pragma unroll
         for (int j = 0; j < 4; ++j) dst[(d4 + j) * 128 + v] = S[j];
@@ -691,20 +752,22 @@
             for (int j = 0; j < 4; ++j) { const int col = 16 * mt + 4 * fq + j; if (col < NCOL) p.XLOC[(size_t)col * 4096 + g * 128 + 16 * nt + fr] = acc[j]; } }
     }
 }
+template <int NB> DI void s5_c_steps(const Prm& p, int col, size_t base, float ar, float ai, float& xr, float& xi) {
+    f32x2v xl[NB];
+#pragma unroll
+    for (int i = 0; i < NB; ++i) xl[i] = *(const f32x2v*)(p.XLOC + (size_t)(col + i) * 4096 + base);
+#pragma unroll
+    for (int i = 0; i < NB; ++i) { *(unsigned*)(p.XPREV + (size_t)(col + i) * 4096 + base) = pk2(xr, xi);
+        const float nr = ar * xr - ai * xi + xl[i].x, ni = ar * xi + ai * xr + xl[i].y; xr = nr; xi = ni; }
+}
 DI void s5_c(const Prm& p, int gtid) {
     if (gtid >= 16 * 2048) return;
     const int seq = gtid >> 11, g = (gtid >> 6) & 31, n = gtid & 63; const bool smp = seq >= 8; const int b = seq & 7;
-    const int col0 = smp ? 2056 + 4 * b : 257 * b, nch = smp ? 4 : 257;
     float xr = 0.f, xi = 0.f; if (smp) { xr = p.ssm_re0[(b * 32 + g) * 64 + n]; xi = p.ssm_im0[(b * 32 + g) * 64 + n]; }
     const float ar = p.A16[2 * (g * 64 + n)], ai = p.A16[2 * (g * 64 + n) + 1];
     const size_t base = (size_t)g * 128 + 2 * n;
-    for (int c0 = 0; c0 < nch; c0 += 8) {
-        f32x2v xl[8];
-#pragma unroll
-        for (int i = 0; i < 8; ++i) if (c0 + i < nch) xl[i] = *(const f32x2v*)(p.XLOC + (size_t)(col0 + c0 + i) * 4096 + base);
-#pragma unroll
-        for (int i = 0; i < 8; ++i) if (c0 + i < nch) { *(unsigned*)(p.XPREV + (size_t)(col0 + c0 + i) * 4096 + base) = pk2(xr, xi);
-            const float nr = ar * xr - ai * xi + xl[i].x, ni = ar * xi + ai * xr + xl[i].y; xr = nr; xi = ni; } }
+    if (smp) s5_c_steps<4>(p, 2056 + 4 * b, base, ar, ai, xr, xi);
+    else { for (int c0 = 0; c0 < 256; c0 += 16) s5_c_steps<16>(p, 257 * b + c0, base, ar, ai, xr, xi); s5_c_steps<1>(p, 257 * b + 256, base, ar, ai, xr, xi); }
     const size_t o = (size_t)(b * 32 + g) * 64 + n;
     p.out[(smp ? O_SRS : O_SRP) + o] = xr; p.out[(smp ? O_SIS : O_SIP) + o] = xi;
 }
@@ -943,7 +1006,7 @@
     const XcdBarrier xb = xcd_barrier_post(p.BAR, xst);
     phase_prologue(p, lds, tid, lane, wave);
     grid.sync();
-    { EpiIn0 E; E.SSQ = p.SSQ; E.LB = p.LB; E.Qh = p.Qh; E.IV = p.IV; E.GS = p.GS; E.U = p.U; E.LOGF = p.LOGF; run_gemm(lds, p.XB, p.Wt1, 2560, 1024, E); }
+    { EpiIn0 E; E.SSQ = p.SSQ; E.RINV = p.RINV; E.LB = p.LB; E.Qh = p.Qh; E.IV = p.IV; E.GS = p.GS; E.U = p.U; E.LOGF = p.LOGF; run_gemm(lds, p.XB, p.Wt1, 2560, 1024, E); }
     xcd_barrier(xb);
     hgrn_b1_all(p, lds, tid, lane, wave);
     s5_b_lds(p, lds, tid, lane, wave);
@@ -956,20 +1019,20 @@
     xcd_barrier(xb);
     { EpiGlu E; E.YG = p.YG; E.CAT = p.CAT; run_gemm(lds, p.YG, p.Wglu, 512, 512, E); }
     xcd_barrier(xb);
-    { EpiRes E; E.XB = p.XB; E.SSQ = p.SSQ; run_gemm_split(lds, p.CAT, p.Wo0, 1024, 1024, E, (float*)p.H); xcd_barrier(xb); gemm_fixup(1024, 1024, E, (const float*)p.H, tid); }
-    xcd_barrier(xb);
-    { EpiUp E; E.SSQ = p.SSQ; E.H = p.H; run_gemm(lds, p.XB, p.Wup0, 4096, 1024, E); }
-    xcd_barrier(xb);
-    { EpiRes E; E.XB = p.XB; E.SSQ = p.SSQ; run_gemm_split(lds, p.H, p.Wdn0, 1024, 4096, E, (float*)p.CAT); xcd_barrier(xb); gemm_fixup(1024, 4096, E, (const float*)p.CAT, tid); }
-    xcd_barrier(xb);
-    { EpiQkv E; E.SSQ = p.SSQ; E.out = p.out; E.Q = p.Q; E.KP = p.KP; E.KS = p.KS; E.VTP = p.VTP; E.VTS = p.VTS; run_gemm(lds, p.XB, p.Wqkv, 3072, 1024, E); }
+    { EpiRes E; E.XB = p.XB; E.SSQ = p.SSQ; run_gemm_split(lds, p.CAT, p.Wo0, 1024, 1024, E, (float*)p.H); xcd_barrier(xb); gemm_fixup(1024, 1024, E, (const float*)p.H, tid); rinv_pass(p, 1024, tid); }
+    xcd_barrier(xb);
+    { EpiUp E; E.SSQ = p.SSQ; E.RINV = p.RINV; E.H = p.H; run_gemm(lds, p.XB, p.Wup0, 4096, 1024, E); }
+    xcd_barrier(xb);
+    { EpiRes E; E.XB = p.XB; E.SSQ = p.SSQ; run_gemm_split(lds, p.H, p.Wdn0, 1024, 4096, E, (float*)p.CAT); xcd_barrier(xb); gemm_fixup(1024, 4096, E, (const float*)p.CAT, tid); rinv_pass(p, 4096, tid); }
+    xcd_barrier(xb);
+    { EpiQkv E; E.SSQ = p.SSQ; E.RINV = p.RINV; E.out = p.out; E.Q = p.Q; E.KP = p.KP; E.KS = p.KS; E.VTP = p.VTP; E.VTS = p.VTS; run_gemm(lds, p.XB, p.Wqkv, 3072, 1024, E); }
     if (gridDim.x > 36) { if (blockIdx.x >= 36) cache_convert(p, (blockIdx.x - 36) * 512 + tid, (gridDim.x - 36) * 512); } else cache_convert(p, gtid, GT);
     xcd_barrier(xb);
     attn_phase(p, gw, NGW, lane);
     xcd_barrier(xb);
-    { EpiRes E; E.XB = p.XB; E.SSQ = p.SSQ; run_gemm_split(lds, p.O, p.Wo1, 1024, 1024, E, (float*)p.H); xcd_barrier(xb); gemm_fixup(1024, 1024, E, (const float*)p.H, tid); }
-    xcd_barrier(xb);
-    { EpiUp E; E.SSQ = p.SSQ; E.H = p.H; run_gemm(lds, p.XB, p.Wup1, 4096, 1024, E); }
+    { EpiRes E; E.XB = p.XB; E.SSQ = p.SSQ; run_gemm_split(lds, p.O, p.Wo1, 1024, 1024, E, (float*)p.H); xcd_barrier(xb); gemm_fixup(1024, 1024, E, (const float*)p.H, tid); rinv_pass(p, 1024, tid); }
+    xcd_barrier(xb);
+    { EpiUp E; E.SSQ = p.SSQ; E.RINV = p.RINV; E.H = p.H; run_gemm(lds, p.XB, p.Wup1, 4096, 1024, E); }
     xcd_barrier(xb);
     { EpiFin E; E.XB = p.XB; E.SSQ = p.SSQ; E.out = p.out; run_gemm_split(lds, p.H, p.Wdn1, 1024, 4096, E, (float*)p.CAT); xcd_barrier(xb); gemm_fixup(1024, 4096, E, (const float*)p.CAT, tid); }
     xcd_barrier(xb);
@@ -997,7 +1060,7 @@
     p.Wt1 = (bf16_t*)take((size_t)2560 * 1024 * 2); p.Wglu = (bf16_t*)take((size_t)512 * 512 * 2); p.Wo0 = (bf16_t*)take((size_t)1024 * 1024 * 2); p.Wup0 = (bf16_t*)take((size_t)4096 * 1024 * 2);
     p.Wdn0 = (bf16_t*)take((size_t)4096 * 1024 * 2); p.Wqkv = (bf16_t*)take((size_t)3072 * 1024 * 2); p.Wo1 = (bf16_t*)take((size_t)1024 * 1024 * 2); p.Wup1 = (bf16_t*)take((size_t)4096 * 1024 * 2);
     p.Wdn1 = (bf16_t*)take((size_t)4096 * 1024 * 2);
-    p.XB = (bf16_t*)take((size_t)MP * 1024 * 2); p.SSQ = (float*)take((size_t)MP * 16 * 4); p.LB = (float*)take(2048); p.KTAB = (float*)take((size_t)32 * 16 * 256 * 4);
+    p.XB = (bf16_t*)take((size_t)MP * 1024 * 2); p.SSQ = (float*)take((size_t)MP * 16 * 4); p.RINV = (float*)take((size_t)MP * 4); p.LB = (float*)take(2048); p.KTAB = (float*)take((size_t)32 * 16 * 256 * 4);
     p.TG = (bf16_t*)take((size_t)32 * 256 * 384 * 2); p.HT = (bf16_t*)take((size_t)32 * 128 * 256 * 2); p.A16 = (float*)take(32 * 64 * 2 * 4); p.BAR = (unsigned*)take(XCD_BAR_WORDS * 4);
     const size_t S0 = off; constexpr size_t SZ512 = (size_t)MP * 512 * 2;
     p.Qh = (bf16_t*)take(SZ512); p.LOGF = (unsigned short*)take(SZ512); p.IV = (bf16_t*)take(SZ512); p.GS = (bf16_t*)take(SZ512); p.U = (bf16_t*)take(SZ512);
```

New measurement: 2.506 ms. Within noise of the previous version (-0.6%).
